# Kernel optimization log

Hardware: AMD Instinct MI355X
Metric: run time of the kernel (lower is better)

Reference implementation:

```python
"""Hybrid decoder trunk: DEPTH layers, each = macaron half-step SwiGLU FFN -> parallel gated token mixing
(stick-breaking attention | dilated sliding-window attention | sliding-window GQA with sinks) -> macaron
half-step SwiGLU FFN, every sub-layer adaLN-modulated by a per-sequence conditioning vector c; final RMSNorm.

Inputs:  x (BATCH, SEQ, D_MODEL) float32, c (BATCH, D_MODEL) float32, plus parameters (see setup_inputs).
Output:  (BATCH, SEQ, D_MODEL).
"""
import math
import jax, jax.numpy as jnp
from jax import lax
import numpy as np

D_MODEL = 1024
BATCH = 8
SEQ = 2048
DEPTH = 2

HEAD_DIM = 64
BLK = 128
H_SB = 4
DIL_PATTERNS = ((128, 1), (512, 4), (2048, 16))
H_PER_DIL = 2
H_DIL = H_PER_DIL * len(DIL_PATTERNS)
H_SWA_Q = 6
H_SWA_KV = 2
SWA_WINDOW = 128
N_BUCKETS = 32
MAX_REL_DIST = 2048
N_SOFT_HEADS = H_DIL + H_SWA_Q
D_FF = 2816
RMS_EPS = 1e-6
ADA_CHUNKS = 9
IN_SPLITS = (H_SB * HEAD_DIM, H_SB * HEAD_DIM, H_SB * HEAD_DIM,
             H_DIL * HEAD_DIM, H_DIL * HEAD_DIM, H_DIL * HEAD_DIM,
             H_SWA_Q * HEAD_DIM, H_SWA_KV * HEAD_DIM, H_SWA_KV * HEAD_DIM,
             D_MODEL, D_MODEL, D_MODEL)
D_IN = sum(IN_SPLITS)


def rmsnorm(x, g):
    xf = x.astype(jnp.float32)
    y = xf * lax.rsqrt(jnp.mean(xf * xf, axis=-1, keepdims=True) + RMS_EPS)
    return (y * g.astype(jnp.float32)).astype(x.dtype)


def swiglu(h, wg, wu, wd):
    return (jax.nn.silu(h @ wg) * (h @ wu)) @ wd


def t5_bucket(n):
    max_exact = N_BUCKETS // 2
    nf = jnp.maximum(n, 1).astype(jnp.float32)
    large = max_exact + (jnp.log(nf / max_exact) / math.log(MAX_REL_DIST / max_exact)
                         * (N_BUCKETS - max_exact)).astype(jnp.int32)
    large = jnp.minimum(large, N_BUCKETS - 1)
    return jnp.where(n < max_exact, n, large)


def band_bias(table_cols, dilation):
    rel = jnp.arange(BLK)[:, None] + BLK - jnp.arange(2 * BLK)[None, :]
    b = t5_bucket(jnp.maximum(rel, 0) * dilation)
    return jnp.transpose(table_cols[b], (2, 0, 1)).astype(jnp.float32)


def banded_attention(q, k, v, bias, max_dist, sinks=None):
    '''Causal softmax attention to keys at distance 0..max_dist (max_dist <= BLK) via banded blocks.
    q (N, L, Hk, G, Dh), k/v (N, L, Hk, Dh), bias (Hk|1, G|1, BLK, 2BLK), sinks (Hk, G) or None.
    Returns out (N, L, Hk, G, Dh) float32 and log-denominator (N, L, Hk, G).'''
    N, L, Hk, G, Dh = q.shape
    nb = L // BLK
    qb = q.reshape(N, nb, BLK, Hk, G, Dh).astype(jnp.float32)

    def band(t):
        tb = t.reshape(N, nb, BLK, Hk, Dh).astype(jnp.float32)
        prev = jnp.pad(tb, ((0, 0), (1, 0), (0, 0), (0, 0), (0, 0)))[:, :-1]
        return jnp.concatenate([prev, tb], axis=2)

    kk, vv = band(k), band(v)
    s = jnp.einsum('nbqhgd,nbkhd->nbhgqk', qb, kk) * (Dh ** -0.5) + bias
    rel = jnp.arange(BLK)[:, None] + BLK - jnp.arange(2 * BLK)[None, :]
    in_band = (rel >= 0) & (rel <= max_dist)
    key_pos = jnp.arange(nb)[:, None] * BLK - BLK + jnp.arange(2 * BLK)[None, :]
    mask = in_band[None] & (key_pos >= 0)[:, None, :]
    s = jnp.where(mask[None, :, None, None], s, -jnp.inf)
    m = jnp.max(s, axis=-1)
    if sinks is not None:
        sk = sinks.astype(jnp.float32)[None, None, :, :, None]
        m = jnp.maximum(m, sk)
    p = jnp.exp(s - m[..., None])
    denom = jnp.sum(p, axis=-1)
    if sinks is not None:
        denom = denom + jnp.exp(sk - m)
    o = jnp.einsum('nbhgqk,nbkhd->nbqhgd', p, vv) / jnp.transpose(denom, (0, 1, 4, 2, 3))[..., None]
    lse = jnp.transpose(m + jnp.log(denom), (0, 1, 4, 2, 3))
    return o.reshape(N, L, Hk, G, Dh), lse.reshape(N, L, Hk, G)


def stick_breaking_mixer(q, k, v):
    '''Strictly causal stick-breaking attention, no positional encoding. q/k/v (B, S, H, Dh).
    A[t,s] = sigmoid(z_ts) * prod_{s<j<t} (1 - sigmoid(z_tj)), evaluated in log space, 128-query blocks.'''
    Bn, S, H, Dh = q.shape
    nb = S // BLK
    kf, vf = k.astype(jnp.float32), v.astype(jnp.float32)
    qb = q.astype(jnp.float32).reshape(Bn, nb, BLK, H, Dh).transpose(1, 0, 2, 3, 4)
    key_pos = jnp.arange(S)

    def block(args):
        qblk, i = args
        z = jnp.einsum('bqhd,bkhd->bhqk', qblk, kf) * (Dh ** -0.5)
        q_pos = i * BLK + jnp.arange(BLK)
        before = key_pos[None, :] < q_pos[:, None]
        log_fail = jnp.where(before, jax.nn.log_sigmoid(-z), 0.0)
        between = lax.cumsum(log_fail, axis=3, reverse=True) - log_fail
        w = jnp.where(before, jnp.exp(jax.nn.log_sigmoid(z) + between), 0.0)
        return jnp.einsum('bhqk,bkhd->bqhd', w, vf)

    o = lax.map(block, (qb, jnp.arange(nb)))
    return o.transpose(1, 0, 2, 3, 4).reshape(Bn, S, H, Dh)


def dilated_mixer(q, k, v, rel_table):
    '''Causal dilated sliding-window attention, one (window, dilation) pair per head group.
    q/k/v (B, S, H_DIL, Dh); group outputs merged per head slot by softmax-denominator weights.
    Returns (B, S, H_PER_DIL, Dh).'''
    Bn, S = q.shape[:2]
    outs, lses = [], []
    for g, (w, d) in enumerate(DIL_PATTERNS):
        hs = slice(g * H_PER_DIL, (g + 1) * H_PER_DIL)
        Ls = S // d
        Lp = -(-Ls // BLK) * BLK

        def sub(t):
            t = t[:, :, hs].reshape(Bn, Ls, d, H_PER_DIL, HEAD_DIM).transpose(0, 2, 1, 3, 4)
            t = t.reshape(Bn * d, Ls, H_PER_DIL, HEAD_DIM)
            return jnp.pad(t, ((0, 0), (0, Lp - Ls), (0, 0), (0, 0)))

        bias = band_bias(rel_table[:, hs], d)[:, None]
        o, lse = banded_attention(sub(q)[:, :, :, None], sub(k), sub(v), bias, w // d)
        o = o[:, :Ls, :, 0].reshape(Bn, d, Ls, H_PER_DIL, HEAD_DIM).transpose(0, 2, 1, 3, 4)
        lse = lse[:, :Ls, :, 0].reshape(Bn, d, Ls, H_PER_DIL).transpose(0, 2, 1, 3)
        outs.append(o.reshape(Bn, S, H_PER_DIL, HEAD_DIM))
        lses.append(lse.reshape(Bn, S, H_PER_DIL))
    alpha = jax.nn.softmax(jnp.stack(lses), axis=0)
    return jnp.sum(alpha[..., None] * jnp.stack(outs), axis=0)


def swa_mixer(q, k, v, rel_table, sinks):
    '''Causal sliding-window GQA (window SWA_WINDOW incl. self) with per-head sinks.
    q (B, S, H_SWA_Q, Dh), k/v (B, S, H_SWA_KV, Dh).'''
    Bn, S = q.shape[:2]
    G = H_SWA_Q // H_SWA_KV
    bias = band_bias(rel_table[:, H_DIL:], 1).reshape(H_SWA_KV, G, BLK, 2 * BLK)
    o, _ = banded_attention(q.reshape(Bn, S, H_SWA_KV, G, HEAD_DIM), k, v, bias,
                            SWA_WINDOW - 1, sinks.reshape(H_SWA_KV, G))
    return o.reshape(Bn, S, H_SWA_Q, HEAD_DIM)


def setup_inputs(seed: int = 0) -> dict:
    key = jax.random.key(seed)
    ks = jax.random.split(key, 18)
    f32 = jnp.float32
    nrm = lambda k, shape, scale: jax.random.normal(k, shape, f32) * scale
    return {
        'x': nrm(ks[0], (BATCH, SEQ, D_MODEL), 1.0),
        'c': nrm(ks[1], (BATCH, D_MODEL), 1.0),
        'w_ada': nrm(ks[2], (DEPTH, D_MODEL, ADA_CHUNKS * D_MODEL), 0.5 * D_MODEL ** -0.5),
        'b_ada': nrm(ks[3], (DEPTH, ADA_CHUNKS * D_MODEL), 0.02),
        'norm_gain': 1.0 + nrm(ks[4], (DEPTH, 3, D_MODEL), 0.05),
        'w_ffn_gate': nrm(ks[5], (DEPTH, 2, D_MODEL, D_FF), D_MODEL ** -0.5),
        'w_ffn_up': nrm(ks[6], (DEPTH, 2, D_MODEL, D_FF), D_MODEL ** -0.5),
        'w_ffn_down': nrm(ks[7], (DEPTH, 2, D_FF, D_MODEL), D_FF ** -0.5),
        'w_in': nrm(ks[8], (DEPTH, D_MODEL, D_IN), D_MODEL ** -0.5),
        'w_br_sb': nrm(ks[9], (DEPTH, H_SB * HEAD_DIM, D_MODEL), (H_SB * HEAD_DIM) ** -0.5),
        'w_br_dil': nrm(ks[10], (DEPTH, H_PER_DIL * HEAD_DIM, D_MODEL), (H_PER_DIL * HEAD_DIM) ** -0.5),
        'w_br_swa': nrm(ks[11], (DEPTH, H_SWA_Q * HEAD_DIM, D_MODEL), (H_SWA_Q * HEAD_DIM) ** -0.5),
        'w_out': nrm(ks[12], (DEPTH, D_MODEL, D_MODEL), D_MODEL ** -0.5),
        'sinks': nrm(ks[13], (DEPTH, H_SWA_Q), 0.5),
        'rel_bias': nrm(ks[14], (N_BUCKETS, N_SOFT_HEADS), 0.5),
        'final_gain': 1.0 + nrm(ks[15], (D_MODEL,), 0.05),
    }


def reference(x, c, w_ada, b_ada, norm_gain, w_ffn_gate, w_ffn_up, w_ffn_down, w_in,
              w_br_sb, w_br_dil, w_br_swa, w_out, sinks, rel_bias, final_gain):
    Bn, S, _ = x.shape
    split_idx = np.cumsum(IN_SPLITS)[:-1].tolist()
    heads = lambda t: t.reshape(Bn, S, -1, HEAD_DIM)
    for l in range(DEPTH):
        mod = (jax.nn.silu(c) @ w_ada[l] + b_ada[l]).reshape(Bn, 3, 3, D_MODEL)[:, :, :, None, :]

        def pre(xx, j):
            return rmsnorm(xx, norm_gain[l, j]) * (1 + mod[:, j, 1]) + mod[:, j, 0]

        h = pre(x, 0)
        x = x + 0.5 * mod[:, 0, 2] * swiglu(h, w_ffn_gate[l, 0], w_ffn_up[l, 0], w_ffn_down[l, 0])

        h = pre(x, 1)
        (q_sb, k_sb, v_sb, q_dil, k_dil, v_dil, q_swa, k_swa, v_swa,
         g_sb, g_dil, g_swa) = jnp.split(h @ w_in[l], split_idx, axis=-1)
        o_sb = stick_breaking_mixer(heads(q_sb), heads(k_sb), heads(v_sb)).reshape(Bn, S, -1).astype(x.dtype)
        o_dil = dilated_mixer(heads(q_dil), heads(k_dil), heads(v_dil), rel_bias).reshape(Bn, S, -1).astype(x.dtype)
        o_swa = swa_mixer(heads(q_swa), heads(k_swa), heads(v_swa), rel_bias, sinks[l]).reshape(Bn, S, -1).astype(x.dtype)
        merged = (jax.nn.sigmoid(g_sb) * (o_sb @ w_br_sb[l])
                  + jax.nn.sigmoid(g_dil) * (o_dil @ w_br_dil[l])
                  + jax.nn.sigmoid(g_swa) * (o_swa @ w_br_swa[l]))
        x = x + mod[:, 1, 2] * (merged @ w_out[l])

        h = pre(x, 2)
        x = x + 0.5 * mod[:, 2, 2] * swiglu(h, w_ffn_gate[l, 1], w_ffn_up[l, 1], w_ffn_down[l, 1])
    return rmsnorm(x, final_gain)
```

## Files before the change

### kernel.hip

```cpp
#include <hip/hip_runtime.h>
#include <cstdio>
#include <cstdint>

#define LAS __attribute__((address_space(3)))
typedef unsigned short bf16;
typedef float f32x4 __attribute__((ext_vector_type(4)));
typedef unsigned u32x2 __attribute__((ext_vector_type(2)));
typedef unsigned u32x4 __attribute__((ext_vector_type(4)));

constexpr int D = 1024, BATCH = 8, SEQ = 2048, M = BATCH * SEQ, DEPTH = 2, HD = 64;
constexpr int DFF = 2816, DIN = 5632, NADA = 9216;
constexpr int C_QSB = 0, C_KSB = 256, C_VSB = 512, C_QDIL = 768, C_KDIL = 1152, C_VDIL = 1536, C_QSWA = 1920, C_KSWA = 2304, C_VSWA = 2432, C_GATE = 2560;
constexpr int OC = 768;
constexpr float RMS_EPS = 1e-6f;
constexpr float QSCALE = 0.125f * 1.4426950408889634f;
constexpr float LOG2E = 1.4426950408889634f;
constexpr int NTHREADS = 512;

constexpr size_t MiB = 1u << 20;
constexpr size_t WS_CTL = 0, WS_MOD = 65536, ZERO_BYTES = 655360;
constexpr size_t WS_SS = 1 * MiB, WS_SW = MiB + MiB / 2, WS_SW_END = WS_SW + (size_t)DEPTH * 3 * BATCH * DIN * 4;
constexpr size_t WS_W = 4 * MiB, WS_H = 52 * MiB, WS_OCAT = 84 * MiB, WS_BIG = 108 * MiB, WS_H2 = 284 * MiB, WS_END = 316 * MiB;
static_assert(WS_MOD + (size_t)DEPTH * BATCH * NADA * 4 <= ZERO_BYTES && WS_SS + 7 * (size_t)M * 4 <= WS_SW && WS_SW_END <= WS_W, "ws map");

enum { I_X = 0, I_C, I_WADA, I_BADA, I_NG, I_WG, I_WU, I_WD, I_WIN, I_WBSB, I_WBDIL, I_WBSWA, I_WOUT, I_SINKS, I_RELB, I_FG };

struct Args { const float* in[16]; float* out; unsigned char* ws; int ph_lo, ph_hi; };

__device__ __forceinline__ unsigned f2bf(float f) { unsigned u = __builtin_bit_cast(unsigned, f); return (u + 0x7fffu + ((u >> 16) & 1u)) >> 16; }
__device__ __forceinline__ float bf2f(unsigned b) { return __builtin_bit_cast(float, b << 16); }
__device__ __forceinline__ unsigned pk2(float lo, float hi) { return f2bf(lo) | (f2bf(hi) << 16); }
__device__ __forceinline__ float wave_sum(float v) {
#pragma unroll
    for (int o = 1; o < 64; o <<= 1) v += __shfl_xor(v, o);
    return v;
}
__device__ __forceinline__ float sigmoidf_(float x) { return 1.0f / (1.0f + __expf(-x)); }

struct Frame {
    LAS unsigned char* lds;
    int tid, lane, wave, G, wg;
    const float* in[16];
    float* X;
    float* mod;
    float* SS;
    float* SW;
    bf16 *H, *H2, *OCAT, *QKVG, *ACT;
    unsigned char* ws;
};

__device__ __forceinline__ const float* modp(const Frame& F, int l, int b, int j, int t) { return F.mod + ((size_t)(l * BATCH + b) * NADA) + (j * 3 + t) * D; }

__device__ __forceinline__ float silu_f(float g) { return g * __builtin_amdgcn_rcpf(1.0f + __expf(-g)); }
__device__ __forceinline__ float sigm_f(float g) { return __builtin_amdgcn_rcpf(1.0f + __expf(-g)); }

__device__ __forceinline__ void ph_adaln(Frame& F) {
    { f32x4* z = (f32x4*)(F.ws + WS_SS); const int nz = (int)((WS_SW_END - WS_SS) / 16); for (int i = F.wg * NTHREADS + F.tid; i < nz; i += F.G * NTHREADS) z[i] = (f32x4){0.f, 0.f, 0.f, 0.f}; }
    LAS float* sc = (LAS float*)F.lds; LAS float* red = sc + 8 * 256;
    const float* c = F.in[I_C]; const float* W = F.in[I_WADA]; const float* bb = F.in[I_BADA];
    for (int it = F.wg; it < DEPTH * 36 * 4; it += F.G) {
        const int kq = it & 3, nb = (it >> 2) % 36, l = it / 144;
        for (int i = F.tid; i < 8 * 256; i += NTHREADS) { const float cv = c[(i >> 8) * D + kq * 256 + (i & 255)]; sc[i] = cv * sigm_f(cv); }
        __syncthreads();
        f32x4 acc[8];
#pragma unroll
        for (int b = 0; b < 8; ++b) acc[b] = (f32x4){0.f, 0.f, 0.f, 0.f};
        const float* wp = W + ((size_t)l * D + kq * 256 + F.wave * 32) * NADA + nb * 256 + 4 * F.lane;
#pragma unroll 4
        for (int kk = 0; kk < 32; ++kk) { const f32x4 wv = *(const f32x4*)(wp + (size_t)kk * NADA);
#pragma unroll
            for (int b = 0; b < 8; ++b) acc[b] += sc[b * 256 + F.wave * 32 + kk] * wv; }
#pragma unroll
        for (int b = 0; b < 8; ++b) *(LAS f32x4*)(red + (F.wave * 8 + b) * 256 + 4 * F.lane) = acc[b];
        __syncthreads();
        { const int b = F.tid >> 6, c4 = (F.tid & 63) * 4; f32x4 sum = (f32x4){0.f, 0.f, 0.f, 0.f};
#pragma unroll
          for (int w = 0; w < 8; ++w) sum += *(const LAS f32x4*)(red + (w * 8 + b) * 256 + c4);
          if (kq == 0) sum += *(const f32x4*)(bb + l * NADA + nb * 256 + c4);
          float* dst = F.mod + (size_t)(l * BATCH + b) * NADA + nb * 256 + c4;
          atomicAdd(dst + 0, sum.x); atomicAdd(dst + 1, sum.y); atomicAdd(dst + 2, sum.z); atomicAdd(dst + 3, sum.w); }
        __syncthreads();
    }
}

__device__ __forceinline__ void ph_prep0(Frame& F) {
    const float* xin = F.in[I_X]; const float* g = F.in[I_NG];
    const int gw = F.wg * (NTHREADS / 64) + F.wave, NGW = F.G * (NTHREADS / 64);
    for (int m = gw; m < M; m += NGW) {
        const int b = m / SEQ; const float* sc = modp(F, 0, b, 0, 1);
        const f32x4* xr = (const f32x4*)(xin + (size_t)m * D) + F.lane;
        f32x4 v[4]; float s = 0.f;
#pragma unroll
        for (int i = 0; i < 4; ++i) { v[i] = xr[64 * i]; s += (v[i].x * v[i].x + v[i].y * v[i].y) + (v[i].z * v[i].z + v[i].w * v[i].w); }
        s = wave_sum(s);
        if (F.lane == 0) F.SS[m] = s;
        u32x2* o = (u32x2*)(F.H + (size_t)m * D) + F.lane;
#pragma unroll
        for (int i = 0; i < 4; ++i) {
            const int c0 = 4 * F.lane + 256 * i; const f32x4 gg = *(const f32x4*)(g + c0), ss = *(const f32x4*)(sc + c0);
            const f32x4 y = v[i] * gg * (1.0f + ss);
            u32x2 w; w.x = pk2(y.x, y.y); w.y = pk2(y.z, y.w); o[64 * i] = w;
        }
    }
}
__device__ __forceinline__ void ph_final(Frame& F) {
    const float* g = F.in[I_FG];
    const int gw = F.wg * (NTHREADS / 64) + F.wave, NGW = F.G * (NTHREADS / 64);
    for (int m = gw; m < M; m += NGW) {
        f32x4* xr = (f32x4*)(F.X + (size_t)m * D) + F.lane;
        f32x4 v[4]; float s = 0.f;
#pragma unroll
        for (int i = 0; i < 4; ++i) { v[i] = xr[64 * i]; s += (v[i].x * v[i].x + v[i].y * v[i].y) + (v[i].z * v[i].z + v[i].w * v[i].w); }
        const float rstd = 1.0f / sqrtf(wave_sum(s) * (1.f / D) + RMS_EPS);
#pragma unroll
        for (int i = 0; i < 4; ++i) { const f32x4 gg = *(const f32x4*)(g + 4 * F.lane + 256 * i); xr[64 * i] = v[i] * rstd * gg; }
    }
}

__device__ __forceinline__ int t5_bucket(int n) {
    if (n < 16) return n;
    int b = 16;
    b += (n >= 22); b += (n >= 30); b += (n >= 40); b += (n >= 54); b += (n >= 73); b += (n >= 99); b += (n >= 134); b += (n >= 182);
    b += (n >= 246); b += (n >= 332); b += (n >= 450); b += (n >= 609); b += (n >= 825); b += (n >= 1117); b += (n >= 1513); b += (n >= 2048);
    return b > 31 ? 31 : b;
}
constexpr size_t WO_GU0 = 0, WO_D0 = 11 * MiB, WO_GU1 = 16 * MiB + MiB / 2, WO_D1 = 27 * MiB + MiB / 2, WO_IN = 33 * MiB, WO_BR = 44 * MiB, WO_OUT = 45 * MiB + MiB / 2;
static_assert(WS_W + WO_OUT + 2 * MiB <= WS_H, "weight copies fit below H");
__host__ __device__ __forceinline__ int perm32(int rho) { const int n = rho >> 4, i = rho & 15; return 8 * (i >> 2) + 4 * n + (i & 3); }

template <bool SW>
__device__ __forceinline__ void cv_item(const float* src, int Nsrc, int srccol, bf16* dst, int Kd, int prow0, int ks0, int kd0, LAS float* scr, int lane, const float* shift, float* sw) {
#pragma unroll 8
    for (int i = 0; i < 32; ++i) { const int kk = 2 * i + (lane >> 5); scr[kk * 33 + (lane & 31)] = src[(size_t)(ks0 + kk) * Nsrc + srccol]; }
    LAS float* sh = scr + 64 * 33;
    if (SW) {
#pragma unroll
        for (int i = 0; i < 8; ++i) sh[i * 64 + lane] = shift[(size_t)i * NADA + ks0 + lane];
    }
    asm volatile("s_waitcnt lgkmcnt(0)" ::: "memory");
    const int c = lane & 7;
#pragma unroll
    for (int j = 0; j < 4; ++j) { const int n = (lane >> 3) + 8 * j; const LAS float* sp = scr + (8 * c) * 33 + n;
        u32x4 o; o.x = pk2(sp[0 * 33], sp[1 * 33]); o.y = pk2(sp[2 * 33], sp[3 * 33]); o.z = pk2(sp[4 * 33], sp[5 * 33]); o.w = pk2(sp[6 * 33], sp[7 * 33]);
        *(u32x4*)(dst + (size_t)(prow0 + n) * Kd + kd0 + 8 * c) = o; }
    if (SW) {
        const int n = lane & 31, bh = lane >> 5; float acc[4] = {0.f, 0.f, 0.f, 0.f};
#pragma unroll 4
        for (int k4 = 0; k4 < 16; ++k4) { const float t0 = scr[(4 * k4) * 33 + n], t1 = scr[(4 * k4 + 1) * 33 + n], t2 = scr[(4 * k4 + 2) * 33 + n], t3 = scr[(4 * k4 + 3) * 33 + n];
#pragma unroll
            for (int b4 = 0; b4 < 4; ++b4) { const f32x4 sv = *(const LAS f32x4*)(sh + (bh * 4 + b4) * 64 + 4 * k4); acc[b4] += (t0 * sv.x + t1 * sv.y) + (t2 * sv.z + t3 * sv.w); } }
#pragma unroll
        for (int b4 = 0; b4 < 4; ++b4) atomicAdd(sw + (size_t)(bh * 4 + b4) * DIN + prow0 + n, acc[b4]);
    }
    asm volatile("s_waitcnt lgkmcnt(0)" ::: "memory");
}
__device__ __forceinline__ void ph_convert(Frame& F, int l) {
    LAS float* scr = (LAS float*)(F.lds + F.wave * 16384);
    const int gw = F.wg * (NTHREADS / 64) + F.wave, NGW = F.G * (NTHREADS / 64);
    unsigned char* wb = F.ws + WS_W;
    constexpr int I_GU = 16 * 176, I_D = 44 * 32, I_IN = 16 * 176, I_B0 = 4 * 32, I_B1 = 2 * 32, I_B2 = 6 * 32, I_O = 16 * 32;
    constexpr int NIT = 2 * I_GU + 2 * I_D + I_IN + I_B0 + I_B1 + I_B2 + I_O;
    const int r = F.lane & 31;
    const float* shl = F.mod + (size_t)l * BATCH * NADA;
    float* swl = F.SW + (size_t)l * 3 * BATCH * DIN;
    for (int it = gw; it < NIT; it += NGW) {
        int x = it;
        if (x < 2 * I_GU) { const int f = x / I_GU; x %= I_GU; const int kb = x / 176, nb = x % 176, p0 = nb * 32, t = p0 >> 8, bj = (p0 >> 7) & 1, wc = (p0 >> 5) & 3;
            const float* src = F.in[bj ? I_WU : I_WG] + (size_t)(l * 2 + f) * D * DFF;
            cv_item<true>(src, DFF, 128 * t + 32 * wc + perm32(r), (bf16*)(wb + (f ? WO_GU1 : WO_GU0)), D, p0, kb * 64, kb * 64, scr, F.lane, shl + (f ? 6 : 0) * D, swl + (f ? 2 : 0) * BATCH * DIN); continue; }
        x -= 2 * I_GU;
        if (x < I_IN) { const int kb = x / 176, nb = x % 176;
            cv_item<true>(F.in[I_WIN] + (size_t)l * D * DIN, DIN, nb * 32 + perm32(r), (bf16*)(wb + WO_IN), D, nb * 32, kb * 64, kb * 64, scr, F.lane, shl + 3 * D, swl + BATCH * DIN); continue; }
        x -= I_IN;
        if (x < 2 * I_D) { const int f = x / I_D; x %= I_D; const int kb = x / 32, nb = x % 32;
            cv_item<false>(F.in[I_WD] + (size_t)(l * 2 + f) * DFF * D, D, nb * 32 + r, (bf16*)(wb + (f ? WO_D1 : WO_D0)), DFF, nb * 32, kb * 64, kb * 64, scr, F.lane, nullptr, nullptr); continue; }
        x -= 2 * I_D;
        if (x < I_B0) { const int kb = x / 32, nb = x % 32;
            cv_item<false>(F.in[I_WBSB] + (size_t)l * 256 * D, D, nb * 32 + perm32(r), (bf16*)(wb + WO_BR), OC, nb * 32, kb * 64, kb * 64, scr, F.lane, nullptr, nullptr); continue; }
        x -= I_B0;
        if (x < I_B1) { const int kb = x / 32, nb = x % 32;
            cv_item<false>(F.in[I_WBDIL] + (size_t)l * 128 * D, D, nb * 32 + perm32(r), (bf16*)(wb + WO_BR), OC, nb * 32, kb * 64, 256 + kb * 64, scr, F.lane, nullptr, nullptr); continue; }
        x -= I_B1;
        if (x < I_B2) { const int kb = x / 32, nb = x % 32;
            cv_item<false>(F.in[I_WBSWA] + (size_t)l * 384 * D, D, nb * 32 + perm32(r), (bf16*)(wb + WO_BR), OC, nb * 32, kb * 64, 384 + kb * 64, scr, F.lane, nullptr, nullptr); continue; }
        x -= I_B2;
        { const int kb = x / 32, nb = x % 32;
            cv_item<false>(F.in[I_WOUT] + (size_t)l * D * D, D, nb * 32 + r, (bf16*)(wb + WO_OUT), D, nb * 32, kb * 64, kb * 64, scr, F.lane, nullptr, nullptr); }
    }
}

namespace pg8 {
typedef short bf16x8 __attribute__((ext_vector_type(8)));
constexpr int BM = 256, BK = 64, HALF = 128, HTB = HALF * BK * 2, STAGE_BYTES = 8 * HTB, NXCD = 8, WGM = 8;
__host__ __device__ __forceinline__ int lds_byte(int r, int c) { const int st = (r >> 4) * 2 + (c >> 5), rr = r & 15, cc = c & 31, ob = rr * 64 + cc * 2; return st * 1024 + (ob ^ (((ob >> 9) & 1) << 5)); }
__host__ __device__ __forceinline__ void stage_rc(int b, int& R, int& C) { const int st = b / 1024, sb = b % 1024, swz = sb ^ (((sb >> 9) & 1) << 5); R = (st >> 1) * 16 + swz / 64; C = (st & 1) * 32 + (swz % 64) / 2; }
struct Unit { int pm, pn, br; };
struct Gemm { const bf16* A; const bf16* Bt; int ld; };
template <int NBR> struct StaticOrderT {
    int nM, nN, nwg, G, c;
    __device__ void init(int M_, int N_, int G_, int c_) { nM = M_ / BM; nN = N_ / BM; nwg = nM * nN; G = G_; c = c_; }
    __device__ bool next(int i, Unit& u) const {
        const long L = (long)(i / NBR) * G + c; if (L >= nwg) return false;
        int wgid = (int)L; { const int q = nwg / NXCD, r = nwg % NXCD, xcd = wgid % NXCD, off = wgid / NXCD; wgid = (xcd < r ? xcd * (q + 1) : r * (q + 1) + (xcd - r) * q) + off; }
        const int nig = WGM * nN, gid = wgid / nig, fm = gid * WGM, gsz = (nM - fm) < WGM ? (nM - fm) : WGM;
        u.pm = fm + ((wgid % nig) % gsz); u.pn = (wgid % nig) / gsz; u.br = i % NBR; return true;
    }
};
struct OrderK : StaticOrderT<1> {
    int ntiles;
    __device__ __forceinline__ int nt(const Unit&) const { return ntiles; }
    __device__ __forceinline__ int kofs(const Unit&) const { return 0; }
};
struct OrderBr : StaticOrderT<3> {
    __device__ __forceinline__ int nt(const Unit& u) const { return u.br == 0 ? 4 : (u.br == 1 ? 2 : 6); }
    __device__ __forceinline__ int kofs(const Unit& u) const { return u.br == 0 ? 0 : (u.br == 1 ? 256 : 384); }
};

template <class Epi, class Sched, bool ALIGN_EPI, bool SP2>
__device__ __forceinline__ void gemm_phase(LAS unsigned char* lds, const Gemm g, const Sched& S, const Epi& E) {
    const int tid = threadIdx.x, wid = __builtin_amdgcn_readfirstlane(tid >> 6), lane = tid & 63, wr = wid >> 2, wc = wid & 3, fr = lane & 15, fq = lane >> 4;
    const int LD = g.ld;
    unsigned voff[2];
#pragma unroll
    for (int i = 0; i < 2; ++i) { int R, C; stage_rc(tid * 16 + i * 8192, R, C); voff[i] = (unsigned)(R * LD + C) * 2u; }
    const size_t kstep = (size_t)(BK * 2);
    const size_t hstep = (size_t)HALF * LD * 2;
    const size_t tstep = 2 * hstep;
    const unsigned ldsw = (unsigned)wid * 1024u;
    const int aoff = lds_byte(wr * 64 + fr, fq * 8), boff = lds_byte(wc * 32 + fr, fq * 8);
#define PG8_SA(b, h) (((b) * 2 + (h)) * HTB)
#define PG8_SB(b, h) ((4 + (b) * 2 + (h)) * HTB)
#define PG8_STAGE(bufoff, gbase) do { _Pragma("unroll") for (int _i = 0; _i < 2; ++_i) \
        __builtin_amdgcn_global_load_lds((const unsigned*)((const char*)(gbase) + voff[_i]), (LAS unsigned*)(lds + (bufoff) + ldsw + _i * 8192), 16, 0, 0); } while (0)
#define PG8_LDA(dst, b, h) do { _Pragma("unroll") for (int m = 0; m < 4; ++m) _Pragma("unroll") for (int k = 0; k < 2; ++k) dst[m][k] = *(const LAS bf16x8*)(lds + PG8_SA(b, h) + aoff + m * 2048 + k * 1024); } while (0)
#define PG8_LDB(dst, b, h) do { _Pragma("unroll") for (int n = 0; n < 2; ++n) _Pragma("unroll") for (int k = 0; k < 2; ++k) dst[n][k] = *(const LAS bf16x8*)(lds + PG8_SB(b, h) + boff + n * 2048 + k * 1024); } while (0)
#define PG8_MMA(ai, bj, At, Bt) do { __builtin_amdgcn_s_setprio(1); _Pragma("unroll") for (int m = 0; m < 4; ++m) _Pragma("unroll") for (int n = 0; n < 2; ++n) _Pragma("unroll") for (int k = 0; k < 2; ++k) \
        acc[ai][bj][m][n] = __builtin_amdgcn_mfma_f32_16x16x32_bf16(Bt[n][k], At[m][k], acc[ai][bj][m][n], 0, 0, 0); __builtin_amdgcn_s_setprio(0); } while (0)
#define PG8_WAIT_V(n) asm volatile("s_waitcnt vmcnt(" #n ")" ::: "memory")
#define PG8_WAIT_L(n) asm volatile("s_waitcnt lgkmcnt(" #n ")" ::: "memory")
#define PG8_BAR __builtin_amdgcn_s_barrier()
#define PG8_SCHED __builtin_amdgcn_sched_barrier(0)
#define PG8_ZERO() do { _Pragma("unroll") for (int a_ = 0; a_ < 2; ++a_) _Pragma("unroll") for (int b_ = 0; b_ < 2; ++b_) _Pragma("unroll") for (int m_ = 0; m_ < 4; ++m_) _Pragma("unroll") for (int n_ = 0; n_ < 2; ++n_) acc[a_][b_][m_][n_] = (f32x4){0.f, 0.f, 0.f, 0.f}; } while (0)
    Unit cur, nxt; int ui = 0;
    if (!S.next(0, cur)) return;
    f32x4 acc[2][2][4][2];
    PG8_ZERO();
    bf16x8 At[4][2], B0[2][2], B1[2][2];
    const char* cA = (const char*)g.A + (size_t)cur.pm * tstep + (size_t)S.kofs(cur) * 2; const char* cB = (const char*)g.Bt + (size_t)cur.pn * tstep + (size_t)S.kofs(cur) * 2;
    if constexpr (SP2) {
        PG8_STAGE(PG8_SB(0, 0), cB); PG8_STAGE(PG8_SB(0, 1), cB + hstep); PG8_STAGE(PG8_SA(0, 0), cA); PG8_STAGE(PG8_SA(0, 1), cA + hstep);
        if (wr == 1) PG8_BAR;
        PG8_WAIT_V(2); PG8_BAR;
        PG8_STAGE(PG8_SB(1, 0), cB + kstep); PG8_STAGE(PG8_SA(1, 0), cA + kstep); PG8_STAGE(PG8_SB(1, 1), cB + hstep + kstep);
        PG8_WAIT_V(6); PG8_BAR;
    } else {
        PG8_STAGE(PG8_SB(0, 0), cB); PG8_STAGE(PG8_SA(0, 0), cA); PG8_STAGE(PG8_SB(0, 1), cB + hstep); PG8_STAGE(PG8_SA(0, 1), cA + hstep);
        if (wr == 1) PG8_BAR;
        PG8_WAIT_V(4); PG8_BAR;
        PG8_STAGE(PG8_SB(1, 0), cB + kstep); PG8_STAGE(PG8_SA(1, 0), cA + kstep); PG8_STAGE(PG8_SB(1, 1), cB + hstep + kstep);
        PG8_WAIT_V(6); PG8_BAR;
    }
    for (;;) {
        const bool has_next = S.next(ui + 1, nxt);
        const char* nA = has_next ? (const char*)g.A + (size_t)nxt.pm * tstep + (size_t)S.kofs(nxt) * 2 : cA; const char* nB = has_next ? (const char*)g.Bt + (size_t)nxt.pn * tstep + (size_t)S.kofs(nxt) * 2 : cB;
        const int nt = S.nt(cur);
        for (int t = 0; t < nt; t += 2) {
            const bool last = (t == nt - 2);
            const char* a1 = cA + (size_t)(t + 1) * kstep;
            const char* a2 = last ? nA : cA + (size_t)(t + 2) * kstep; const char* b2 = last ? nB : cB + (size_t)(t + 2) * kstep;
            const char* a3 = a2 + kstep; const char* b3 = b2 + kstep;
            if constexpr (SP2) {
            PG8_LDB(B0, 0, 0); PG8_LDB(B1, 0, 1); PG8_SCHED; PG8_LDA(At, 0, 0); PG8_STAGE(PG8_SA(1, 1), a1 + hstep);
            PG8_WAIT_V(8); PG8_WAIT_L(0); PG8_BAR; PG8_MMA(0, 0, At, B0); PG8_MMA(0, 1, At, B1); PG8_BAR; PG8_SCHED;
            PG8_LDA(At, 0, 1); PG8_STAGE(PG8_SB(0, 0), b2); PG8_STAGE(PG8_SB(0, 1), b2 + hstep); PG8_STAGE(PG8_SA(0, 0), a2);
            PG8_WAIT_V(8); PG8_WAIT_L(0); PG8_BAR; PG8_MMA(1, 0, At, B0); PG8_MMA(1, 1, At, B1); PG8_BAR; PG8_SCHED;
            PG8_LDB(B0, 1, 0); PG8_LDB(B1, 1, 1); PG8_SCHED; PG8_LDA(At, 1, 0); PG8_STAGE(PG8_SA(0, 1), a2 + hstep);
            PG8_WAIT_V(8); PG8_WAIT_L(0); PG8_BAR; PG8_MMA(0, 0, At, B0); PG8_MMA(0, 1, At, B1); PG8_BAR; PG8_SCHED;
            PG8_LDA(At, 1, 1); PG8_STAGE(PG8_SB(1, 0), b3); PG8_STAGE(PG8_SB(1, 1), b3 + hstep); PG8_STAGE(PG8_SA(1, 0), a3);
            PG8_WAIT_V(8); PG8_WAIT_L(0); PG8_BAR; PG8_MMA(1, 0, At, B0); PG8_MMA(1, 1, At, B1); PG8_BAR; PG8_SCHED;
            } else {
            PG8_LDB(B0, 0, 0); PG8_SCHED; PG8_LDA(At, 0, 0); PG8_STAGE(PG8_SA(1, 1), a1 + hstep);
            PG8_WAIT_L(8); PG8_BAR; PG8_WAIT_L(0); PG8_MMA(0, 0, At, B0); PG8_BAR; PG8_SCHED;
            PG8_LDB(B1, 0, 1); PG8_STAGE(PG8_SB(0, 0), b2);
            PG8_BAR; PG8_WAIT_L(0); PG8_MMA(0, 1, At, B1); PG8_BAR;
            PG8_LDA(At, 0, 1); PG8_STAGE(PG8_SA(0, 0), a2);
            PG8_BAR; PG8_WAIT_L(0); PG8_MMA(1, 0, At, B0); PG8_BAR; PG8_SCHED;
            PG8_STAGE(PG8_SB(0, 1), b2 + hstep);
            PG8_WAIT_V(6); PG8_BAR; PG8_MMA(1, 1, At, B1); PG8_BAR;
            PG8_LDB(B0, 1, 0); PG8_SCHED; PG8_LDA(At, 1, 0); PG8_STAGE(PG8_SA(0, 1), a2 + hstep);
            PG8_WAIT_L(8); PG8_BAR; PG8_WAIT_L(0); PG8_MMA(0, 0, At, B0); PG8_BAR; PG8_SCHED;
            PG8_LDB(B1, 1, 1); PG8_STAGE(PG8_SB(1, 0), b3);
            PG8_BAR; PG8_WAIT_L(0); PG8_MMA(0, 1, At, B1); PG8_BAR;
            PG8_LDA(At, 1, 1); PG8_STAGE(PG8_SA(1, 0), a3);
            PG8_BAR; PG8_WAIT_L(0); PG8_MMA(1, 0, At, B0); PG8_BAR; PG8_SCHED;
            PG8_STAGE(PG8_SB(1, 1), b3 + hstep);
            PG8_WAIT_V(6); PG8_BAR; PG8_MMA(1, 1, At, B1); PG8_BAR;
            }
        }
        if constexpr (ALIGN_EPI) { if (wr == 0) PG8_BAR; }
        const bool keep = E(acc, cur, wr, wc, fr, fq);
        if (!has_next) break;
        if (!keep) PG8_ZERO();
        cur = nxt; cA = nA; cB = nB; ++ui;
        if constexpr (ALIGN_EPI) { if (wr == 1) PG8_BAR; }
    }
    PG8_WAIT_V(0);
    if constexpr (!ALIGN_EPI) { if (wr == 0) PG8_BAR; }
    PG8_BAR;
#undef PG8_SA
#undef PG8_SB
#undef PG8_STAGE
#undef PG8_LDA
#undef PG8_LDB
#undef PG8_MMA
#undef PG8_WAIT_V
#undef PG8_WAIT_L
#undef PG8_BAR
#undef PG8_SCHED
#undef PG8_ZERO
}

template <bool NEXT, bool HALFCS> struct EpiXupd {
    const float* xin; float* xout; const float* gate0;
    bf16* hout; const float* ng; const float* nscale0; float* ss;
    __device__ __forceinline__ bool operator()(f32x4 (&acc)[2][2][4][2], const Unit& u, int wr, int wc, int fr, int fq) const {
        const float* const xin = this->xin; float* const xout = this->xout; const float* const gate0 = this->gate0; constexpr float cs = HALFCS ? 0.5f : 1.0f;
        bf16* const hout = this->hout; const float* const ng = this->ng; const float* const nscale0 = this->nscale0; float* const ss = this->ss;
        const int row0 = u.pm * BM + wr * 64 + fr, col0 = u.pn * BM + wc * 32 + 4 * fq; const int b = u.pm >> 3;
        const float* gp = gate0 + (size_t)b * NADA + col0;
        f32x4 cv[2][2], gs[2][2];
#pragma unroll
        for (int bj = 0; bj < 2; ++bj)
#pragma unroll
            for (int n = 0; n < 2; ++n) { cv[bj][n] = *(const f32x4*)(gp + bj * HALF + n * 16) * cs;
                if (NEXT) gs[bj][n] = *(const f32x4*)(ng + col0 + bj * HALF + n * 16) * (1.0f + *(const f32x4*)(nscale0 + (size_t)b * NADA + col0 + bj * HALF + n * 16)); }
#pragma unroll
        for (int ai = 0; ai < 2; ++ai)
#pragma unroll
            for (int m = 0; m < 4; ++m) { const int row = row0 + ai * HALF + m * 16; const size_t off = (size_t)row * D + col0; float sq = 0.f;
#pragma unroll
                for (int bj = 0; bj < 2; ++bj)
#pragma unroll
                    for (int n = 0; n < 2; ++n) { const f32x4 xv = *(const f32x4*)(xin + off + bj * HALF + n * 16); const f32x4 xn = xv + cv[bj][n] * acc[ai][bj][m][n];
                        *(f32x4*)(xout + off + bj * HALF + n * 16) = xn;
                        if (NEXT) { sq += (xn.x * xn.x + xn.y * xn.y) + (xn.z * xn.z + xn.w * xn.w); const f32x4 hv = xn * gs[bj][n];
                            u32x2 w; w.x = pk2(hv.x, hv.y); w.y = pk2(hv.z, hv.w); *(u32x2*)(hout + off + bj * HALF + n * 16) = w; } }
                if (NEXT) { sq += __shfl_xor(sq, 16); sq += __shfl_xor(sq, 32); if (fq == 0) atomicAdd(ss + row, sq); } }
        return false;
    }
};
struct EpiSwiglu {
    bf16* act; const float* ss; const float* sw0;
    __device__ __forceinline__ bool operator()(f32x4 (&acc)[2][2][4][2], const Unit& u, int wr, int wc, int fr, int fq) const {
        const int row0 = u.pm * BM + wr * 64 + fr, col0 = u.pn * HALF + wc * 32 + 8 * fq;
        const float* sp = sw0 + (size_t)(u.pm >> 3) * DIN + u.pn * BM + wc * 32 + 4 * fq;
        f32x4 sv[2][2];
#pragma unroll
        for (int bj = 0; bj < 2; ++bj)
#pragma unroll
            for (int n = 0; n < 2; ++n) sv[bj][n] = *(const f32x4*)(sp + bj * HALF + n * 16);
#pragma unroll
        for (int ai = 0; ai < 2; ++ai)
#pragma unroll
            for (int m = 0; m < 4; ++m) {
                const int row = row0 + ai * HALF + m * 16; const float rs = __builtin_amdgcn_rsqf(ss[row] * (1.0f / D) + RMS_EPS);
                const f32x4 g0 = acc[ai][0][m][0] * rs + sv[0][0], g1 = acc[ai][0][m][1] * rs + sv[0][1], u0 = acc[ai][1][m][0] * rs + sv[1][0], u1 = acc[ai][1][m][1] * rs + sv[1][1];
                u32x4 w;
                w.x = pk2(silu_f(g0[0]) * u0[0], silu_f(g0[1]) * u0[1]); w.y = pk2(silu_f(g0[2]) * u0[2], silu_f(g0[3]) * u0[3]);
                w.z = pk2(silu_f(g1[0]) * u1[0], silu_f(g1[1]) * u1[1]); w.w = pk2(silu_f(g1[2]) * u1[2], silu_f(g1[3]) * u1[3]);
                *(u32x4*)(act + (size_t)row * DFF + col0) = w;
            }
        return false;
    }
};
struct EpiQkvg {
    bf16* out; const float* ss; const float* sw0;
    __device__ __forceinline__ bool operator()(f32x4 (&acc)[2][2][4][2], const Unit& u, int wr, int wc, int fr, int fq) const {
        const int row0 = u.pm * BM + wr * 64 + fr;
        const float* sp = sw0 + (size_t)(u.pm >> 3) * DIN + u.pn * BM + wc * 32 + 4 * fq;
        float rs[2][4];
#pragma unroll
        for (int ai = 0; ai < 2; ++ai)
#pragma unroll
            for (int m = 0; m < 4; ++m) rs[ai][m] = __builtin_amdgcn_rsqf(ss[row0 + ai * HALF + m * 16] * (1.0f / D) + RMS_EPS);
#pragma unroll
        for (int bj = 0; bj < 2; ++bj) {
            const int c = u.pn * BM + bj * HALF;
            const bool isq = (c < C_KSB) || (c >= C_QDIL && c < C_KDIL) || (c >= C_QSWA && c < C_KSWA), isg = c >= C_GATE;
            const int col0 = c + wc * 32 + 8 * fq;
            const f32x4 s0 = *(const f32x4*)(sp + bj * HALF), s1 = *(const f32x4*)(sp + bj * HALF + 16);
#pragma unroll
            for (int ai = 0; ai < 2; ++ai)
#pragma unroll
                for (int m = 0; m < 4; ++m) {
                    f32x4 v0 = acc[ai][bj][m][0] * rs[ai][m] + s0, v1 = acc[ai][bj][m][1] * rs[ai][m] + s1;
                    if (isq) { v0 = v0 * QSCALE; v1 = v1 * QSCALE; }
                    if (isg) {
#pragma unroll
                        for (int e = 0; e < 4; ++e) { v0[e] = sigm_f(v0[e]); v1[e] = sigm_f(v1[e]); } }
                    u32x4 w; w.x = pk2(v0[0], v0[1]); w.y = pk2(v0[2], v0[3]); w.z = pk2(v1[0], v1[1]); w.w = pk2(v1[2], v1[3]);
                    *(u32x4*)(out + (size_t)(row0 + ai * HALF + m * 16) * DIN + col0) = w;
                }
        }
        return false;
    }
};
struct EpiBranch {
    const bf16* gates;
    bf16* out;
    __device__ __forceinline__ bool operator()(f32x4 (&acc)[2][2][4][2], const Unit& u, int wr, int wc, int fr, int fq) const {
        const int row0 = u.pm * BM + wr * 64 + fr; const int br = u.br;
#pragma unroll
        for (int ai = 0; ai < 2; ++ai)
#pragma unroll
            for (int m = 0; m < 4; ++m)
#pragma unroll
                for (int bj = 0; bj < 2; ++bj) {
                    const int row = row0 + ai * HALF + m * 16, col0 = u.pn * BM + bj * HALF + wc * 32 + 8 * fq;
                    const u32x4 sc = *(const u32x4*)(gates + (size_t)row * DIN + br * D + col0);
                    float f[8] = {bf2f(sc.x & 0xffffu), bf2f(sc.x >> 16), bf2f(sc.y & 0xffffu), bf2f(sc.y >> 16), bf2f(sc.z & 0xffffu), bf2f(sc.z >> 16), bf2f(sc.w & 0xffffu), bf2f(sc.w >> 16)};
                    if (br < 2) {
                        const u32x4 sn = *(const u32x4*)(gates + (size_t)row * DIN + (br + 1) * D + col0);
                        const float d[8] = {bf2f(sn.x & 0xffffu), bf2f(sn.x >> 16), bf2f(sn.y & 0xffffu), bf2f(sn.y >> 16), bf2f(sn.z & 0xffffu), bf2f(sn.z >> 16), bf2f(sn.w & 0xffffu), bf2f(sn.w >> 16)};
#pragma unroll
                        for (int e = 0; e < 8; ++e) f[e] = f[e] * __builtin_amdgcn_rcpf(fmaxf(d[e], 1e-30f));
                    }
                    f32x4 v0 = acc[ai][bj][m][0], v1 = acc[ai][bj][m][1];
                    v0[0] *= f[0]; v0[1] *= f[1]; v0[2] *= f[2]; v0[3] *= f[3]; v1[0] *= f[4]; v1[1] *= f[5]; v1[2] *= f[6]; v1[3] *= f[7];
                    if (br < 2) { acc[ai][bj][m][0] = v0; acc[ai][bj][m][1] = v1; }
                    else { u32x4 w; w.x = pk2(v0[0], v0[1]); w.y = pk2(v0[2], v0[3]); w.z = pk2(v1[0], v1[1]); w.w = pk2(v1[2], v1[3]); *(u32x4*)(out + (size_t)row * D + col0) = w; }
                }
        return br < 2;
    }
};
}

template <bool NEXT, bool HALFCS>
__device__ __forceinline__ void ph_xupd(Frame& F, const bf16* A, int K, const bf16* Bt, const float* xin, float* xout, bf16* hout, int l, int j, int nl, int nj) {
    pg8::Gemm g{A, Bt, K}; pg8::OrderK S; S.init(M, D, F.G, F.wg); S.ntiles = K / 64;
    const float* gate0 = F.mod + (size_t)l * BATCH * NADA + (j * 3 + 2) * D;
    pg8::EpiXupd<NEXT, HALFCS> E{xin, xout, gate0, NEXT ? hout : nullptr, NEXT ? F.in[I_NG] + (nl * 3 + nj) * D : nullptr, NEXT ? F.mod + (size_t)nl * BATCH * NADA + (nj * 3 + 1) * D : nullptr, NEXT ? F.SS + (size_t)(nl * 3 + nj) * M : nullptr};
    pg8::gemm_phase<pg8::EpiXupd<NEXT, HALFCS>, pg8::OrderK, false, true>(F.lds, g, S, E);
}
__device__ __forceinline__ void ph_ffn_up(Frame& F, const bf16* A, const bf16* Bt, int l, int j) {
    pg8::Gemm g{A, Bt, D}; pg8::OrderK S; S.init(M, 2 * DFF, F.G, F.wg); S.ntiles = D / 64;
    pg8::EpiSwiglu E{F.ACT, F.SS + (size_t)(l * 3 + j) * M, F.SW + (size_t)(l * 3 + j) * BATCH * DIN};
    pg8::gemm_phase<pg8::EpiSwiglu, pg8::OrderK, true, true>(F.lds, g, S, E);
}
__device__ __forceinline__ void ph_inproj(Frame& F, int l) {
    pg8::Gemm g{F.H, (const bf16*)(F.ws + WS_W + WO_IN), D}; pg8::OrderK S; S.init(M, DIN, F.G, F.wg); S.ntiles = D / 64;
    pg8::EpiQkvg E{F.QKVG, F.SS + (size_t)(l * 3 + 1) * M, F.SW + (size_t)(l * 3 + 1) * BATCH * DIN};
    pg8::gemm_phase<pg8::EpiQkvg, pg8::OrderK, true, true>(F.lds, g, S, E);
}
__device__ __forceinline__ void ph_branch(Frame& F) {
    pg8::Gemm g{F.OCAT, (const bf16*)(F.ws + WS_W + WO_BR), OC}; pg8::OrderBr S; S.init(M, D, F.G, F.wg);
    pg8::EpiBranch E{F.QKVG + C_GATE, F.H};
    pg8::gemm_phase<pg8::EpiBranch, pg8::OrderBr, true, true>(F.lds, g, S, E);
}

namespace att {
typedef float f32x16 __attribute__((ext_vector_type(16)));
typedef short bf16x8 __attribute__((ext_vector_type(8)));
typedef short s16x4 __attribute__((ext_vector_type(4)));
typedef short v4i16_t __attribute__((ext_vector_type(4)));
constexpr int KP = 144, LW_K = 0, LW_V = 4608, LW_F = 8704, LW_BYTES = 9216, LDS_BTAB = 8 * LW_BYTES, BT_PITCH = 132;
#define ATT_FENCE() asm volatile("" ::: "memory")
__device__ __forceinline__ int crow(int r, int h) { return (r & 3) + 8 * (r >> 2) + 4 * h; }
__device__ __forceinline__ s16x4 vtr(const LAS unsigned char* p) { return __builtin_bit_cast(s16x4, __builtin_amdgcn_ds_read_tr16_b64_v4i16((LAS v4i16_t*)p)); }
__device__ __forceinline__ float swap_other(float x, int hh) { auto rr = __builtin_amdgcn_permlane32_swap(__float_as_uint(x), __float_as_uint(x), false, false); return __uint_as_float(hh ? rr[0] : rr[1]); }

struct KVRegs { u32x4 k[4], v[4]; };
__device__ __forceinline__ void kv_issue(KVRegs& R, const bf16* base, int kcol, int vcol, const int (&tok)[4], int lane) {
#pragma unroll
    for (int i = 0; i < 4; ++i) { const bf16* pr = base + (size_t)tok[i] * DIN + (lane & 7) * 8; R.k[i] = *(const u32x4*)(pr + kcol); R.v[i] = *(const u32x4*)(pr + vcol); }
}
__device__ __forceinline__ void kv_write(LAS unsigned char* wl, const KVRegs& R, int lane) {
    const int row = lane >> 3, ch = lane & 7;
    ATT_FENCE();
#pragma unroll
    for (int i = 0; i < 4; ++i) { *(LAS u32x4*)(wl + LW_K + (row + 8 * i) * KP + ch * 16) = R.k[i]; *(LAS u32x4*)(wl + LW_V + (ch >> 2) * 2048 + (row + 8 * i) * 64 + (ch & 3) * 16) = R.v[i]; }
    ATT_FENCE();
}
__device__ __forceinline__ f32x16 qk_tile(const LAS unsigned char* wl, const bf16x8 (&qf)[4], int lane) {
    const LAS unsigned char* kp = wl + LW_K + (lane & 31) * KP + (lane >> 5) * 16;
    f32x16 S = {};
#pragma unroll
    for (int d0 = 0; d0 < 4; ++d0) { const bf16x8 kf = *(const LAS bf16x8*)(kp + d0 * 32); S = __builtin_amdgcn_mfma_f32_32x32x16_bf16(kf, qf[d0], S, 0, 0, 0); }
    return S;
}
__device__ __forceinline__ void pv_tile(const LAS unsigned char* wl, const float (&w)[16], f32x16& o0, f32x16& o1, int lane) {
    const int hh = lane >> 5;
    const LAS unsigned char* vp = wl + LW_V + ((lane >> 4) & 1) * 32 + (lane & 3) * 8 + (4 * hh + ((lane & 15) >> 2)) * 64;
#pragma unroll
    for (int s2 = 0; s2 < 2; ++s2) {
        u32x4 pw; pw.x = pk2(w[8 * s2 + 0], w[8 * s2 + 1]); pw.y = pk2(w[8 * s2 + 2], w[8 * s2 + 3]); pw.z = pk2(w[8 * s2 + 4], w[8 * s2 + 5]); pw.w = pk2(w[8 * s2 + 6], w[8 * s2 + 7]);
        const bf16x8 pa = __builtin_bit_cast(bf16x8, pw);
#pragma unroll
        for (int dh = 0; dh < 2; ++dh) {
            const s16x4 lo = vtr(vp + dh * 2048 + s2 * 1024), hi = vtr(vp + dh * 2048 + s2 * 1024 + 512);
            const bf16x8 vf = {lo[0], lo[1], lo[2], lo[3], hi[0], hi[1], hi[2], hi[3]};
            if (dh == 0) o0 = __builtin_amdgcn_mfma_f32_32x32x16_bf16(pa, vf, o0, 0, 0, 0); else o1 = __builtin_amdgcn_mfma_f32_32x32x16_bf16(pa, vf, o1, 0, 0, 0);
        }
    }
}
__device__ __forceinline__ void store_o(LAS unsigned char* wl, const f32x16& o0, const f32x16& o1, float qscale, bf16* dst, const int (&qtok)[4], int lane) {
    const int r = lane & 31, hh = lane >> 5;
    LAS float* fs = (LAS float*)(wl + LW_F); LAS unsigned short* stg = (LAS unsigned short*)(wl + LW_K);
    ATT_FENCE();
    if (hh == 0) fs[r] = qscale;
    ATT_FENCE();
#pragma unroll
    for (int gi = 0; gi < 4; ++gi) { const f32x4 sc = *(const LAS f32x4*)(fs + 8 * gi + 4 * hh);
#pragma unroll
        for (int e = 0; e < 4; ++e) { const int q = 8 * gi + 4 * hh + e; stg[q * 64 + r] = (unsigned short)f2bf(o0[4 * gi + e] * sc[e]); stg[q * 64 + 32 + r] = (unsigned short)f2bf(o1[4 * gi + e] * sc[e]); } }
    ATT_FENCE();
#pragma unroll
    for (int i = 0; i < 4; ++i) { const int row = (lane >> 3) + 8 * i; const u32x4 v = *(const LAS u32x4*)(stg + row * 64 + (lane & 7) * 8); *(u32x4*)(dst + (size_t)qtok[i] * OC + (lane & 7) * 8) = v; }
    ATT_FENCE();
}

__device__ __forceinline__ void sb_item(const bf16* qkvg, bf16* ocat, int b, int h, int qt, LAS unsigned char* wl, int lane) {
    const int r = lane & 31, hh = lane >> 5; const bf16* base = qkvg + (size_t)b * SEQ * DIN;
    bf16x8 qf[4];
#pragma unroll
    for (int d0 = 0; d0 < 4; ++d0) qf[d0] = *(const bf16x8*)(base + (size_t)(qt * 32 + r) * DIN + C_QSB + h * HD + 16 * d0 + 8 * hh);
    f32x16 o0 = {}, o1 = {}; float carry = 1.0f;
    for (int kt = qt; kt >= 0; --kt) {
        int tok[4];
#pragma unroll
        for (int i = 0; i < 4; ++i) tok[i] = kt * 32 + (lane >> 3) + 8 * i;
        KVRegs R; kv_issue(R, base, C_KSB + h * HD, C_VSB + h * HD, tok, lane); kv_write(wl, R, lane);
        const f32x16 S = qk_tile(wl, qf, lane);
        float f[16], be[16];
#pragma unroll
        for (int g = 0; g < 16; ++g) { const float e = __builtin_amdgcn_exp2f(fminf(S[g], 80.f)); const float fr = __builtin_amdgcn_rcpf(1.0f + e); f[g] = fr; be[g] = e * fr; }
        if (kt == qt) {
#pragma unroll
            for (int g = 0; g < 16; ++g) { const bool valid = crow(g, hh) < r; f[g] = valid ? f[g] : 1.0f; be[g] = valid ? be[g] : 0.0f; }
        }
        float X[16], T0[4], T1[4];
#pragma unroll
        for (int gi = 0; gi < 4; ++gi) { const float L3 = f[4 * gi + 3], L2 = f[4 * gi + 2] * L3, L1 = f[4 * gi + 1] * L2, L0 = f[4 * gi] * L1;
            X[4 * gi + 3] = 1.0f; X[4 * gi + 2] = L3; X[4 * gi + 1] = L2; X[4 * gi] = L1;
            auto rr = __builtin_amdgcn_permlane32_swap(__float_as_uint(L0), __float_as_uint(L0), false, false); T0[gi] = __uint_as_float(rr[0]); T1[gi] = __uint_as_float(rr[1]); }
        float E[4]; E[3] = carry; E[2] = E[3] * (T0[3] * T1[3]); E[1] = E[2] * (T0[2] * T1[2]); E[0] = E[1] * (T0[1] * T1[1]); carry = E[0] * (T0[0] * T1[0]);
        float w[16];
#pragma unroll
        for (int g = 0; g < 16; ++g) { const float eg = hh ? E[g >> 2] : E[g >> 2] * T1[g >> 2]; w[g] = be[g] * (eg * X[g]); }
        pv_tile(wl, w, o0, o1, lane);
        if (__all(carry < 1.2e-38f)) break;
    }
    int qtok[4];
#pragma unroll
    for (int i = 0; i < 4; ++i) qtok[i] = qt * 32 + (lane >> 3) + 8 * i;
    store_o(wl, o0, o1, 1.0f, ocat + (size_t)b * SEQ * OC + h * HD, qtok, lane);
}

struct BandState { float m, l; f32x16 o0, o1; };
__device__ __forceinline__ void band_group(BandState& st, const bf16* base, int qtok, int qcol, int kcol, int vcol, int d, int sstep, int P0, int kres, int NT, int maxd,
                                           const LAS float* bt, LAS unsigned char* wl, int lane) {
    const int r = lane & 31, hh = lane >> 5;
    LAS float* fs = (LAS float*)(wl + LW_F);
    bf16x8 qf[4];
#pragma unroll
    for (int d0 = 0; d0 < 4; ++d0) qf[d0] = *(const bf16x8*)(base + (size_t)qtok * DIN + qcol + 16 * d0 + 8 * hh);
    for (int c = 0; c < NT; ++c) {
        const int idx0 = P0 - 128 + 32 * c;
        if (idx0 + 31 < 0) continue;
        int tok[4];
#pragma unroll
        for (int i = 0; i < 4; ++i) { const int ix = idx0 + (lane >> 3) + 8 * i; const int tk = kres + d * (ix < 0 ? 0 : ix); tok[i] = tk > SEQ - 1 ? SEQ - 1 : tk; }
        KVRegs R; kv_issue(R, base, kcol, vcol, tok, lane); kv_write(wl, R, lane);
        const f32x16 S = qk_tile(wl, qf, lane);
        float sc[16]; bool valid[16]; float mx = -1e30f;
#pragma unroll
        for (int g = 0; g < 16; ++g) { const int k = crow(g, hh), rel = sstep * r + 128 - 32 * c - k; valid[g] = (rel >= 0) && (rel <= maxd) && (idx0 + k >= 0);
            const int ri = rel < 0 ? 0 : (rel > 128 ? 128 : rel); sc[g] = S[g] + bt[ri]; mx = fmaxf(mx, valid[g] ? sc[g] : -1e30f); }
        mx = fmaxf(mx, swap_other(mx, hh));
        if (__any(mx > st.m + 8.0f)) {
            const float mn = fmaxf(st.m, mx), fsc = __builtin_amdgcn_exp2f(st.m - mn); st.l *= fsc; st.m = mn;
            ATT_FENCE(); if (hh == 0) fs[r] = fsc; ATT_FENCE();
#pragma unroll
            for (int gi = 0; gi < 4; ++gi) { const f32x4 fv = *(const LAS f32x4*)(fs + 8 * gi + 4 * hh);
#pragma unroll
                for (int e = 0; e < 4; ++e) { st.o0[4 * gi + e] *= fv[e]; st.o1[4 * gi + e] *= fv[e]; } }
            ATT_FENCE();
        }
        float w[16]; float ls = 0.f;
#pragma unroll
        for (int g = 0; g < 16; ++g) { w[g] = valid[g] ? __builtin_amdgcn_exp2f(sc[g] - st.m) : 0.0f; ls += w[g]; }
        st.l += ls;
        pv_tile(wl, w, st.o0, st.o1, lane);
    }
}
}

__device__ __forceinline__ void ph_attn(Frame& F, int l) {
    using namespace att;
    LAS float* btab = (LAS float*)(F.lds + LDS_BTAB);
    const float* relb = F.in[I_RELB];
    for (int idx = F.tid; idx < 12 * 129; idx += NTHREADS) { const int head = idx / 129, rel = idx % 129; const int dd = head < 2 ? 1 : (head < 4 ? 4 : (head < 6 ? 16 : 1));
        btab[head * BT_PITCH + rel] = relb[t5_bucket(rel * dd) * 12 + head] * LOG2E; }
    __syncthreads();
    LAS unsigned char* wl = F.lds + F.wave * LW_BYTES;
    const int lane = F.lane, r = lane & 31, hh = lane >> 5;
    const int gw = F.wg * (NTHREADS / 64) + F.wave, NGW = F.G * (NTHREADS / 64);
    for (int it = gw; it < 1024 + 2048 + 3072; it += NGW) {
        if (it < 1024) {
            const int b = it >> 7, slot = (it >> 6) & 1, r16 = (it >> 2) & 15, i0 = (it & 3) * 32;
            const bf16* base = F.QKVG + (size_t)b * SEQ * DIN; const int qtok = r16 + 16 * (i0 + r);
            BandState st; st.m = -1e30f; st.l = 0.f; st.o0 = f32x16{}; st.o1 = f32x16{};
            band_group(st, base, qtok, C_QDIL + (4 + slot) * HD, C_KDIL + (4 + slot) * HD, C_VDIL + (4 + slot) * HD, 16, 1, i0, r16, 5, 128, btab + (4 + slot) * BT_PITCH, wl, lane);
            band_group(st, base, qtok, C_QDIL + (2 + slot) * HD, C_KDIL + (2 + slot) * HD, C_VDIL + (2 + slot) * HD, 4, 4, (r16 >> 2) + 4 * i0, r16 & 3, 8, 128, btab + (2 + slot) * BT_PITCH, wl, lane);
            band_group(st, base, qtok, C_QDIL + slot * HD, C_KDIL + slot * HD, C_VDIL + slot * HD, 1, 16, r16 + 16 * i0, 0, 20, 128, btab + slot * BT_PITCH, wl, lane);
            const float lt = st.l + swap_other(st.l, hh);
            int qt4[4];
#pragma unroll
            for (int i = 0; i < 4; ++i) qt4[i] = r16 + 16 * (i0 + (lane >> 3) + 8 * i);
            store_o(wl, st.o0, st.o1, 1.0f / lt, F.OCAT + (size_t)b * SEQ * OC + 256 + slot * HD, qt4, lane);
        } else if (it < 3072) {
            const int x = it - 1024, qt = 63 - (x >> 5), b = (x & 31) >> 2, h = x & 3;
            sb_item(F.QKVG, F.OCAT, b, h, qt, wl, lane);
        } else {
            const int x = it - 3072, hq = x % 6, qt = (x / 6) % 64, b = x / 384, kv = hq / 3;
            const bf16* base = F.QKVG + (size_t)b * SEQ * DIN;
            const float sk = F.in[I_SINKS][l * 6 + hq] * LOG2E;
            BandState st; st.m = sk; st.l = 0.f; st.o0 = f32x16{}; st.o1 = f32x16{};
            band_group(st, base, qt * 32 + r, C_QSWA + hq * HD, C_KSWA + kv * HD, C_VSWA + kv * HD, 1, 1, qt * 32, 0, 5, 127, btab + (6 + hq) * BT_PITCH, wl, lane);
            const float lt = st.l + swap_other(st.l, hh) + __builtin_amdgcn_exp2f(sk - st.m);
            int qt4[4];
#pragma unroll
            for (int i = 0; i < 4; ++i) qt4[i] = qt * 32 + (lane >> 3) + 8 * i;
            store_o(wl, st.o0, st.o1, 1.0f / lt, F.OCAT + (size_t)b * SEQ * OC + 384 + hq * HD, qt4, lane);
        }
    }
}

#define XB_TMO      128
#define XB_XCNT(j)  (256  + 64 * (j))
#define XB_XSUB(j)  (1280 + 64 * (j))
#define XB_XGEN(j)  (2304 + 64 * (j))
#define XB_TOP      3328
#define XB_TOPGEN   3392
#define XCD_BAR_WORDS 3456
#define XB_SPIN_CAP (1u << 18)
__device__ __forceinline__ unsigned xb_ld(unsigned* p)              { return __hip_atomic_load(p, __ATOMIC_RELAXED, __HIP_MEMORY_SCOPE_AGENT); }
__device__ __forceinline__ unsigned xb_add(unsigned* p, unsigned v) { return __hip_atomic_fetch_add(p, v, __ATOMIC_RELAXED, __HIP_MEMORY_SCOPE_AGENT); }
__device__ __forceinline__ unsigned xb_xcc_id() { return (unsigned)__builtin_amdgcn_s_getreg((3 << 11) | 20) & 0xFu; }
#define XB_SPIN(cond, bar) do { unsigned _sp = 0; while (cond) { __builtin_amdgcn_s_sleep(1); \
    if ((++_sp & 255u) == 0u) { if (xb_ld(&(bar)[XB_TMO])) break; if (_sp > XB_SPIN_CAP) { atomicAdd(&(bar)[XB_TMO], 1u); break; } } } } while (0)
struct XcdBarrier { unsigned* bar; unsigned x; volatile LAS unsigned* st; };
__device__ __forceinline__ XcdBarrier xcd_barrier_post(unsigned* bar, volatile LAS unsigned* st) {
    XcdBarrier b; b.bar = bar; b.x = xb_xcc_id(); b.st = st;
    if (threadIdx.x == 0) (void)xb_add(&bar[XB_XCNT(b.x)], 1u);
    return b;
}
__device__ __forceinline__ void xcd_barrier_complete(unsigned* bar, unsigned x, unsigned& nloc, unsigned& nx) {
    const unsigned G = gridDim.x * gridDim.y * gridDim.z;
    unsigned sum, cnt, mine, sp = 0u;
    for (;;) {
        sum = 0u; cnt = 0u; mine = 0u;
#pragma unroll
        for (unsigned j = 0; j < 16; ++j) { const unsigned c = xb_ld(&bar[XB_XCNT(j)]); sum += c; cnt += (c > 0u) ? 1u : 0u; mine = (j == x) ? c : mine; }
        if (sum == G) break;
        __builtin_amdgcn_s_sleep(1);
        if ((++sp & 255u) == 0u) { if (xb_ld(&bar[XB_TMO])) break; if (sp > XB_SPIN_CAP) { atomicAdd(&bar[XB_TMO], 1u); break; } }
    }
    nloc = mine > 0u ? mine : 1u; nx = cnt > 0u ? cnt : 1u;
}
__device__ __forceinline__ void xcd_barrier(const XcdBarrier& b) {
    asm volatile("s_waitcnt vmcnt(0)" ::: "memory");
    __syncthreads();
    if (threadIdx.x == 0) {
        unsigned* bar = b.bar;
        __builtin_amdgcn_s_waitcnt(0);
        unsigned nloc = b.st[0], nx = b.st[1];
        if (nloc == 0u) { xcd_barrier_complete(bar, b.x, nloc, nx); b.st[0] = nloc; b.st[1] = nx; }
        const unsigned old = xb_add(&bar[XB_XSUB(b.x)], 1u);
        const unsigned gen = old / nloc;
        if (old + 1u == (gen + 1u) * nloc) {
            __builtin_amdgcn_fence(__ATOMIC_RELEASE, "agent");
            asm volatile("s_waitcnt vmcnt(0)" ::: "memory");
            const unsigned og = xb_add(&bar[XB_TOP], 1u);
            const unsigned tg = og / nx;
            if (og + 1u == (tg + 1u) * nx) xb_add(&bar[XB_TOPGEN], 1u);
            else XB_SPIN(xb_ld(&bar[XB_TOPGEN]) == tg, bar);
            __builtin_amdgcn_fence(__ATOMIC_ACQUIRE, "agent");
            xb_add(&bar[XB_XGEN(b.x)], 1u);
            asm volatile("s_waitcnt vmcnt(0)" ::: "memory");
        } else {
            XB_SPIN(xb_ld(&bar[XB_XGEN(b.x)]) == gen, bar);
            __builtin_amdgcn_fence(__ATOMIC_ACQUIRE, "agent");
            asm volatile("s_waitcnt vmcnt(0)" ::: "memory");
        }
    }
    __syncthreads();
}

#ifndef MK_ONE_LAUNCH
#define MK_ONE_LAUNCH 1
#endif
constexpr int NPHASE = 20;
constexpr int RING_BYTES = 131072, MISC_OFF = RING_BYTES + 320, LDS_BYTES = 147456;
static_assert(XCD_BAR_WORDS * 4 <= (int)WS_MOD && att::LDS_BTAB + 12 * att::BT_PITCH * 4 <= RING_BYTES, "maps");

__global__ void __launch_bounds__(NTHREADS, 2) mk_fwd(Args a) {
    extern __shared__ __attribute__((aligned(16))) unsigned char lds[];
    Frame F;
    F.lds = (LAS unsigned char*)lds; F.tid = threadIdx.x; F.lane = F.tid & 63; F.wave = __builtin_amdgcn_readfirstlane(F.tid >> 6); F.G = gridDim.x; F.wg = blockIdx.x;
#pragma unroll
    for (int i = 0; i < 16; ++i) F.in[i] = a.in[i];
    F.X = a.out; F.ws = a.ws; F.mod = (float*)(a.ws + WS_MOD); F.SS = (float*)(a.ws + WS_SS); F.SW = (float*)(a.ws + WS_SW); F.H = (bf16*)(a.ws + WS_H); F.H2 = (bf16*)(a.ws + WS_H2); F.OCAT = (bf16*)(a.ws + WS_OCAT); F.QKVG = (bf16*)(a.ws + WS_BIG); F.ACT = (bf16*)(a.ws + WS_BIG);
    volatile LAS unsigned* MISC = (volatile LAS unsigned*)(F.lds + MISC_OFF);
    if (F.tid < 32) MISC[F.tid] = 0u;
    __syncthreads();
    const int lo = a.ph_lo, hi = a.ph_hi;
    XcdBarrier bar; bar.bar = (unsigned*)(a.ws + WS_CTL); bar.x = 0; bar.st = nullptr;
    if (hi - lo > 1) bar = xcd_barrier_post((unsigned*)(a.ws + WS_CTL), MISC + 8);
    unsigned char* const wb = a.ws + WS_W;
#define PHASE(k, ...) do { if (lo <= (k) && (k) < hi) { __VA_ARGS__; if ((k) + 1 < hi) xcd_barrier(bar); } } while (0)
#define LAYER(l, XIN0, P) \
    PHASE((P) + 0, ph_ffn_up(F, F.H, (const bf16*)(wb + WO_GU0), (l), 0)); \
    PHASE((P) + 1, ph_xupd<true, true>(F, F.ACT, DFF, (const bf16*)(wb + WO_D0), (XIN0), F.X, F.H, (l), 0, (l), 1)); \
    PHASE((P) + 2, ph_inproj(F, (l))); \
    PHASE((P) + 3, ph_attn(F, (l))); \
    PHASE((P) + 4, ph_branch(F)); \
    PHASE((P) + 5, ph_xupd<true, false>(F, F.H, D, (const bf16*)(wb + WO_OUT), F.X, F.X, F.H2, (l), 1, (l), 2)); \
    PHASE((P) + 6, ph_ffn_up(F, F.H2, (const bf16*)(wb + WO_GU1), (l), 2)); \
    PHASE((P) + 7, ph_xupd<((l) + 1 < DEPTH), true>(F, F.ACT, DFF, (const bf16*)(wb + WO_D1), F.X, F.X, F.H, (l), 2, (l) + 1, 0))
    PHASE(0, ph_adaln(F));
    PHASE(1, ph_convert(F, 0); ph_prep0(F));
    LAYER(0, F.in[I_X], 2);
    PHASE(10, ph_convert(F, 1));
    LAYER(1, F.X, 11);
    PHASE(NPHASE - 1, ph_final(F));
#undef LAYER
#undef PHASE
}

extern "C" void kernel_launch(void* const* d_in, const int* in_sizes, int n_in, void* d_out, int out_size, void* d_ws, size_t ws_size, hipStream_t stream) {
    static int grid = 0;
    if (grid == 0) {
        if (n_in != 16 || in_sizes[0] != M * D || out_size != M * D || ws_size < WS_END) { fprintf(stderr, "kernel_launch: unexpected shapes (n_in %d, in0 %d, out %d, ws %zu)\n", n_in, n_in > 0 ? in_sizes[0] : -1, out_size, ws_size); grid = -1; return; }
        int dev = 0, cus = 0, per_cu = 0;
        if (hipGetDevice(&dev) != hipSuccess || hipDeviceGetAttribute(&cus, hipDeviceAttributeMultiprocessorCount, dev) != hipSuccess) { grid = -1; return; }
        if (hipFuncSetAttribute((const void*)mk_fwd, hipFuncAttributeMaxDynamicSharedMemorySize, LDS_BYTES) != hipSuccess) { fprintf(stderr, "kernel_launch: hipFuncSetAttribute failed\n"); grid = -1; return; }
        if (hipOccupancyMaxActiveBlocksPerMultiprocessor(&per_cu, (const void*)mk_fwd, NTHREADS, LDS_BYTES) != hipSuccess || per_cu < 1) { fprintf(stderr, "kernel_launch: occupancy query reports %d workgroups per CU\n", per_cu); (void)hipGetLastError(); grid = -1; return; }
        grid = cus;
    }
    if (grid < 0) return;
    Args a{};
    for (int i = 0; i < 16; ++i) a.in[i] = (const float*)d_in[i];
    a.out = (float*)d_out; a.ws = (unsigned char*)d_ws;
#if MK_ONE_LAUNCH
    (void)hipMemsetAsync((char*)d_ws + WS_CTL, 0, ZERO_BYTES, stream);
    a.ph_lo = 0; a.ph_hi = NPHASE;
    hipLaunchKernelGGL(mk_fwd, dim3(grid), dim3(NTHREADS), LDS_BYTES, stream, a);
#else
    for (int ph = 0; ph < NPHASE; ++ph) { a.ph_lo = ph; a.ph_hi = ph + 1; hipLaunchKernelGGL(mk_fwd, dim3(grid), dim3(NTHREADS), LDS_BYTES, stream, a); }
#endif
}
```

Measured before the change: 2.112 ms.

## Prefetch attention KV tiles, split GEMM tail tiles, restructure epilogues and wave assignment

Several independent changes land together. Attention loops now double-buffer K/V register loads one tile ahead, and the relative-bias table is padded with -inf sentinels so validity masks can be dropped. Waves are split between dilated items and stick-breaking/SWA items, and the GEMM scheduler can split a partial last wave into half-M tiles to balance the tail. GEMM epilogues are reordered to batch global loads before use, pk2 uses a hardware bf16 convert, and the WGM grouping changes from 8 to 4. These target latency stalls and load imbalance, at the cost of more register pressure and more complex control flow.

```diff
diff --git a/kernel.hip b/kernel.hip
--- a/kernel.hip
+++ b/kernel.hip
@@ -29,7 +29,8 @@
 
 __device__ __forceinline__ unsigned f2bf(float f) { unsigned u = __builtin_bit_cast(unsigned, f); return (u + 0x7fffu + ((u >> 16) & 1u)) >> 16; }
 __device__ __forceinline__ float bf2f(unsigned b) { return __builtin_bit_cast(float, b << 16); }
-__device__ __forceinline__ unsigned pk2(float lo, float hi) { return f2bf(lo) | (f2bf(hi) << 16); }
+typedef float f32x2_t __attribute__((ext_vector_type(2))); typedef __bf16 bf16x2_t __attribute__((ext_vector_type(2)));
+__device__ __forceinline__ unsigned pk2(float lo, float hi) { const f32x2_t v = {lo, hi}; const bf16x2_t b = __builtin_convertvector(v, bf16x2_t); return __builtin_bit_cast(unsigned, b); }
 __device__ __forceinline__ float wave_sum(float v) {
 #pragma unroll
     for (int o = 1; o < 64; o <<= 1) v += __shfl_xor(v, o);
@@ -191,17 +192,24 @@
 
 namespace pg8 {
 typedef short bf16x8 __attribute__((ext_vector_type(8)));
-constexpr int BM = 256, BK = 64, HALF = 128, HTB = HALF * BK * 2, STAGE_BYTES = 8 * HTB, NXCD = 8, WGM = 8;
+constexpr int BM = 256, BK = 64, HALF = 128, HTB = HALF * BK * 2, STAGE_BYTES = 8 * HTB, NXCD = 8, WGM = 4;
 __host__ __device__ __forceinline__ int lds_byte(int r, int c) { const int st = (r >> 4) * 2 + (c >> 5), rr = r & 15, cc = c & 31, ob = rr * 64 + cc * 2; return st * 1024 + (ob ^ (((ob >> 9) & 1) << 5)); }
 __host__ __device__ __forceinline__ void stage_rc(int b, int& R, int& C) { const int st = b / 1024, sb = b % 1024, swz = sb ^ (((sb >> 9) & 1) << 5); R = (st >> 1) * 16 + swz / 64; C = (st & 1) * 32 + (swz % 64) / 2; }
-struct Unit { int pm, pn, br; };
+struct Unit { int pm, pn, br, hf; };
 struct Gemm { const bf16* A; const bf16* Bt; int ld; };
 template <int NBR> struct StaticOrderT {
-    int nM, nN, nwg, G, c;
-    __device__ void init(int M_, int N_, int G_, int c_) { nM = M_ / BM; nN = N_ / BM; nwg = nM * nN; G = G_; c = c_; }
+    int nM, nN, nwg, G, c; bool split;
+    __device__ void init(int M_, int N_, int G_, int c_, bool split_ = false) { nM = M_ / BM; nN = N_ / BM; nwg = nM * nN; G = G_; c = c_; split = split_; }
     __device__ bool next(int i, Unit& u) const {
-        const long L = (long)(i / NBR) * G + c; if (L >= nwg) return false;
-        int wgid = (int)L; { const int q = nwg / NXCD, r = nwg % NXCD, xcd = wgid % NXCD, off = wgid / NXCD; wgid = (xcd < r ? xcd * (q + 1) : r * (q + 1) + (xcd - r) * q) + off; }
+        const int ti = i / NBR, full = nwg / G, R = nwg - full * G;
+        int wgid; u.hf = 0;
+        if (ti < full) wgid = ti * G + c;
+        else if (ti == full && R > 0) {
+            if (split && 2 * R <= G) { const int t = 8 * (c >> 4) + (c & 7);
+                if (t >= R) return false; wgid = full * G + t; u.hf = 1 + ((c >> 3) & 1); }
+            else { if (c >= R) return false; wgid = full * G + c; } }
+        else return false;
+        { const int q = nwg / NXCD, r = nwg % NXCD, xcd = wgid % NXCD, off = wgid / NXCD; wgid = (xcd < r ? xcd * (q + 1) : r * (q + 1) + (xcd - r) * q) + off; }
         const int nig = WGM * nN, gid = wgid / nig, fm = gid * WGM, gsz = (nM - fm) < WGM ? (nM - fm) : WGM;
         u.pm = fm + ((wgid % nig) % gsz); u.pn = (wgid % nig) / gsz; u.br = i % NBR; return true;
     }
@@ -246,7 +254,7 @@
     f32x4 acc[2][2][4][2];
     PG8_ZERO();
     bf16x8 At[4][2], B0[2][2], B1[2][2];
-    const char* cA = (const char*)g.A + (size_t)cur.pm * tstep + (size_t)S.kofs(cur) * 2; const char* cB = (const char*)g.Bt + (size_t)cur.pn * tstep + (size_t)S.kofs(cur) * 2;
+    const char* cA = (const char*)g.A + (size_t)cur.pm * tstep + (size_t)S.kofs(cur) * 2 + (cur.hf == 2 ? hstep : 0); const char* cB = (const char*)g.Bt + (size_t)cur.pn * tstep + (size_t)S.kofs(cur) * 2;
     if constexpr (SP2) {
         PG8_STAGE(PG8_SB(0, 0), cB); PG8_STAGE(PG8_SB(0, 1), cB + hstep); PG8_STAGE(PG8_SA(0, 0), cA); PG8_STAGE(PG8_SA(0, 1), cA + hstep);
         if (wr == 1) PG8_BAR;
@@ -262,8 +270,8 @@
     }
     for (;;) {
         const bool has_next = S.next(ui + 1, nxt);
-        const char* nA = has_next ? (const char*)g.A + (size_t)nxt.pm * tstep + (size_t)S.kofs(nxt) * 2 : cA; const char* nB = has_next ? (const char*)g.Bt + (size_t)nxt.pn * tstep + (size_t)S.kofs(nxt) * 2 : cB;
-        const int nt = S.nt(cur);
+        const char* nA = has_next ? (const char*)g.A + (size_t)nxt.pm * tstep + (size_t)S.kofs(nxt) * 2 + (nxt.hf == 2 ? hstep : 0) : cA; const char* nB = has_next ? (const char*)g.Bt + (size_t)nxt.pn * tstep + (size_t)S.kofs(nxt) * 2 : cB;
+        const int nt = S.nt(cur); const bool whole = cur.hf == 0;
         for (int t = 0; t < nt; t += 2) {
             const bool last = (t == nt - 2);
             const char* a1 = cA + (size_t)(t + 1) * kstep;
@@ -272,12 +280,12 @@
             if constexpr (SP2) {
             PG8_LDB(B0, 0, 0); PG8_LDB(B1, 0, 1); PG8_SCHED; PG8_LDA(At, 0, 0); PG8_STAGE(PG8_SA(1, 1), a1 + hstep);
             PG8_WAIT_V(8); PG8_WAIT_L(0); PG8_BAR; PG8_MMA(0, 0, At, B0); PG8_MMA(0, 1, At, B1); PG8_BAR; PG8_SCHED;
-            PG8_LDA(At, 0, 1); PG8_STAGE(PG8_SB(0, 0), b2); PG8_STAGE(PG8_SB(0, 1), b2 + hstep); PG8_STAGE(PG8_SA(0, 0), a2);
-            PG8_WAIT_V(8); PG8_WAIT_L(0); PG8_BAR; PG8_MMA(1, 0, At, B0); PG8_MMA(1, 1, At, B1); PG8_BAR; PG8_SCHED;
+            if (whole) PG8_LDA(At, 0, 1); PG8_STAGE(PG8_SB(0, 0), b2); PG8_STAGE(PG8_SB(0, 1), b2 + hstep); PG8_STAGE(PG8_SA(0, 0), a2);
+            PG8_WAIT_V(8); PG8_WAIT_L(0); PG8_BAR; if (whole) { PG8_MMA(1, 0, At, B0); PG8_MMA(1, 1, At, B1); } PG8_BAR; PG8_SCHED;
             PG8_LDB(B0, 1, 0); PG8_LDB(B1, 1, 1); PG8_SCHED; PG8_LDA(At, 1, 0); PG8_STAGE(PG8_SA(0, 1), a2 + hstep);
             PG8_WAIT_V(8); PG8_WAIT_L(0); PG8_BAR; PG8_MMA(0, 0, At, B0); PG8_MMA(0, 1, At, B1); PG8_BAR; PG8_SCHED;
-            PG8_LDA(At, 1, 1); PG8_STAGE(PG8_SB(1, 0), b3); PG8_STAGE(PG8_SB(1, 1), b3 + hstep); PG8_STAGE(PG8_SA(1, 0), a3);
-            PG8_WAIT_V(8); PG8_WAIT_L(0); PG8_BAR; PG8_MMA(1, 0, At, B0); PG8_MMA(1, 1, At, B1); PG8_BAR; PG8_SCHED;
+            if (whole) PG8_LDA(At, 1, 1); PG8_STAGE(PG8_SB(1, 0), b3); PG8_STAGE(PG8_SB(1, 1), b3 + hstep); PG8_STAGE(PG8_SA(1, 0), a3);
+            PG8_WAIT_V(8); PG8_WAIT_L(0); PG8_BAR; if (whole) { PG8_MMA(1, 0, At, B0); PG8_MMA(1, 1, At, B1); } PG8_BAR; PG8_SCHED;
             } else {
             PG8_LDB(B0, 0, 0); PG8_SCHED; PG8_LDA(At, 0, 0); PG8_STAGE(PG8_SA(1, 1), a1 + hstep);
             PG8_WAIT_L(8); PG8_BAR; PG8_WAIT_L(0); PG8_MMA(0, 0, At, B0); PG8_BAR; PG8_SCHED;
@@ -328,33 +336,58 @@
         bf16* const hout = this->hout; const float* const ng = this->ng; const float* const nscale0 = this->nscale0; float* const ss = this->ss;
         const int row0 = u.pm * BM + wr * 64 + fr, col0 = u.pn * BM + wc * 32 + 4 * fq; const int b = u.pm >> 3;
         const float* gp = gate0 + (size_t)b * NADA + col0;
-        f32x4 cv[2][2], gs[2][2];
-#pragma unroll
-        for (int bj = 0; bj < 2; ++bj)
-#pragma unroll
-            for (int n = 0; n < 2; ++n) { cv[bj][n] = *(const f32x4*)(gp + bj * HALF + n * 16) * cs;
-                if (NEXT) gs[bj][n] = *(const f32x4*)(ng + col0 + bj * HALF + n * 16) * (1.0f + *(const f32x4*)(nscale0 + (size_t)b * NADA + col0 + bj * HALF + n * 16)); }
-#pragma unroll
-        for (int ai = 0; ai < 2; ++ai)
-#pragma unroll
-            for (int m = 0; m < 4; ++m) { const int row = row0 + ai * HALF + m * 16; const size_t off = (size_t)row * D + col0; float sq = 0.f;
-#pragma unroll
-                for (int bj = 0; bj < 2; ++bj)
-#pragma unroll
-                    for (int n = 0; n < 2; ++n) { const f32x4 xv = *(const f32x4*)(xin + off + bj * HALF + n * 16); const f32x4 xn = xv + cv[bj][n] * acc[ai][bj][m][n];
-                        *(f32x4*)(xout + off + bj * HALF + n * 16) = xn;
-                        if (NEXT) { sq += (xn.x * xn.x + xn.y * xn.y) + (xn.z * xn.z + xn.w * xn.w); const f32x4 hv = xn * gs[bj][n];
-                            u32x2 w; w.x = pk2(hv.x, hv.y); w.y = pk2(hv.z, hv.w); *(u32x2*)(hout + off + bj * HALF + n * 16) = w; } }
-                if (NEXT) { sq += __shfl_xor(sq, 16); sq += __shfl_xor(sq, 32); if (fq == 0) atomicAdd(ss + row, sq); } }
+        { f32x4 cv[2][2];
+#pragma unroll
+          for (int bj = 0; bj < 2; ++bj)
+#pragma unroll
+              for (int n = 0; n < 2; ++n) cv[bj][n] = *(const f32x4*)(gp + bj * HALF + n * 16) * cs;
+#pragma unroll
+          for (int ai = 0; ai < 2; ++ai)
+#pragma unroll
+              for (int bj = 0; bj < 2; ++bj)
+#pragma unroll
+                  for (int m = 0; m < 4; ++m)
+#pragma unroll
+                      for (int n = 0; n < 2; ++n) acc[ai][bj][m][n] *= cv[bj][n]; }
+        f32x4 gs[2][2];
+        if (NEXT) { f32x4 t0[2][2], t1[2][2];
+#pragma unroll
+          for (int bj = 0; bj < 2; ++bj)
+#pragma unroll
+              for (int n = 0; n < 2; ++n) { t0[bj][n] = *(const f32x4*)(ng + col0 + bj * HALF + n * 16); t1[bj][n] = *(const f32x4*)(nscale0 + (size_t)b * NADA + col0 + bj * HALF + n * 16); }
+#pragma unroll
+          for (int bj = 0; bj < 2; ++bj)
+#pragma unroll
+              for (int n = 0; n < 2; ++n) gs[bj][n] = t0[bj][n] * (1.0f + t1[bj][n]); }
+        f32x4 xv[3][2][2];
+#define XU_LOAD(g) do { _Pragma("unroll") for (int bj = 0; bj < 2; ++bj) _Pragma("unroll") for (int n = 0; n < 2; ++n) \
+            xv[(g) % 3][bj][n] = *(const f32x4*)(xin + (size_t)(row0 + ((g) >> 2) * HALF + ((g) & 3) * 16) * D + col0 + bj * HALF + n * 16); } while (0)
+        XU_LOAD(0); XU_LOAD(1);
+#pragma unroll
+        for (int g = 0; g < 8; ++g) {
+            if (g + 2 < 8) XU_LOAD(g + 2);
+            asm volatile("" ::: "memory");
+            const int ai = g >> 2, m = g & 3; const int row = row0 + ai * HALF + m * 16; const size_t off = (size_t)row * D + col0; float sq = 0.f;
+#pragma unroll
+            for (int bj = 0; bj < 2; ++bj)
+#pragma unroll
+                for (int n = 0; n < 2; ++n) { const f32x4 xn = xv[g % 3][bj][n] + acc[ai][bj][m][n];
+                    *(f32x4*)(xout + off + bj * HALF + n * 16) = xn;
+                    if (NEXT) { sq += (xn.x * xn.x + xn.y * xn.y) + (xn.z * xn.z + xn.w * xn.w); const f32x4 hv = xn * gs[bj][n];
+                        u32x2 w; w.x = pk2(hv.x, hv.y); w.y = pk2(hv.z, hv.w); *(u32x2*)(hout + off + bj * HALF + n * 16) = w; } }
+            if (NEXT) { sq += __shfl_xor(sq, 16); sq += __shfl_xor(sq, 32); if (fq == 0) atomicAdd(ss + row, sq); }
+            asm volatile("" ::: "memory");
+        }
+#undef XU_LOAD
         return false;
     }
 };
 struct EpiSwiglu {
     bf16* act; const float* ss; const float* sw0;
     __device__ __forceinline__ bool operator()(f32x4 (&acc)[2][2][4][2], const Unit& u, int wr, int wc, int fr, int fq) const {
-        const int row0 = u.pm * BM + wr * 64 + fr, col0 = u.pn * HALF + wc * 32 + 8 * fq;
+        const int row0 = u.pm * BM + (u.hf == 2 ? HALF : 0) + wr * 64 + fr, col0 = u.pn * HALF + wc * 32 + 8 * fq;
         const float* sp = sw0 + (size_t)(u.pm >> 3) * DIN + u.pn * BM + wc * 32 + 4 * fq;
-        f32x4 sv[2][2];
+        f32x4 sv[2][2]; float sq[2][4];
 #pragma unroll
         for (int bj = 0; bj < 2; ++bj)
 #pragma unroll
@@ -362,35 +395,47 @@
 #pragma unroll
         for (int ai = 0; ai < 2; ++ai)
 #pragma unroll
+            for (int m = 0; m < 4; ++m) sq[ai][m] = ss[row0 + ((ai == 1 && u.hf != 0) ? 0 : ai) * HALF + m * 16];
+        asm volatile("" ::: "memory");
+#pragma unroll
+        for (int ai = 0; ai < 2; ++ai) { if (ai == 1 && u.hf != 0) break;
+#pragma unroll
             for (int m = 0; m < 4; ++m) {
-                const int row = row0 + ai * HALF + m * 16; const float rs = __builtin_amdgcn_rsqf(ss[row] * (1.0f / D) + RMS_EPS);
+                const int row = row0 + ai * HALF + m * 16; const float rs = __builtin_amdgcn_rsqf(sq[ai][m] * (1.0f / D) + RMS_EPS);
                 const f32x4 g0 = acc[ai][0][m][0] * rs + sv[0][0], g1 = acc[ai][0][m][1] * rs + sv[0][1], u0 = acc[ai][1][m][0] * rs + sv[1][0], u1 = acc[ai][1][m][1] * rs + sv[1][1];
                 u32x4 w;
                 w.x = pk2(silu_f(g0[0]) * u0[0], silu_f(g0[1]) * u0[1]); w.y = pk2(silu_f(g0[2]) * u0[2], silu_f(g0[3]) * u0[3]);
                 w.z = pk2(silu_f(g1[0]) * u1[0], silu_f(g1[1]) * u1[1]); w.w = pk2(silu_f(g1[2]) * u1[2], silu_f(g1[3]) * u1[3]);
                 *(u32x4*)(act + (size_t)row * DFF + col0) = w;
-            }
+            } }
         return false;
     }
 };
 struct EpiQkvg {
     bf16* out; const float* ss; const float* sw0;
     __device__ __forceinline__ bool operator()(f32x4 (&acc)[2][2][4][2], const Unit& u, int wr, int wc, int fr, int fq) const {
-        const int row0 = u.pm * BM + wr * 64 + fr;
+        const int row0 = u.pm * BM + (u.hf == 2 ? HALF : 0) + wr * 64 + fr; const int nai = u.hf != 0 ? 1 : 2;
         const float* sp = sw0 + (size_t)(u.pm >> 3) * DIN + u.pn * BM + wc * 32 + 4 * fq;
-        float rs[2][4];
+        float rs[2][4]; f32x4 sv[2][2];
+#pragma unroll
+        for (int bj = 0; bj < 2; ++bj) { sv[bj][0] = *(const f32x4*)(sp + bj * HALF); sv[bj][1] = *(const f32x4*)(sp + bj * HALF + 16); }
 #pragma unroll
         for (int ai = 0; ai < 2; ++ai)
 #pragma unroll
-            for (int m = 0; m < 4; ++m) rs[ai][m] = __builtin_amdgcn_rsqf(ss[row0 + ai * HALF + m * 16] * (1.0f / D) + RMS_EPS);
+            for (int m = 0; m < 4; ++m) rs[ai][m] = ss[row0 + (ai < nai ? ai : 0) * HALF + m * 16];
+        asm volatile("" ::: "memory");
+#pragma unroll
+        for (int ai = 0; ai < 2; ++ai)
+#pragma unroll
+            for (int m = 0; m < 4; ++m) rs[ai][m] = __builtin_amdgcn_rsqf(rs[ai][m] * (1.0f / D) + RMS_EPS);
 #pragma unroll
         for (int bj = 0; bj < 2; ++bj) {
             const int c = u.pn * BM + bj * HALF;
             const bool isq = (c < C_KSB) || (c >= C_QDIL && c < C_KDIL) || (c >= C_QSWA && c < C_KSWA), isg = c >= C_GATE;
             const int col0 = c + wc * 32 + 8 * fq;
-            const f32x4 s0 = *(const f32x4*)(sp + bj * HALF), s1 = *(const f32x4*)(sp + bj * HALF + 16);
-#pragma unroll
-            for (int ai = 0; ai < 2; ++ai)
+            const f32x4 s0 = sv[bj][0], s1 = sv[bj][1];
+#pragma unroll
+            for (int ai = 0; ai < 2; ++ai) { if (ai >= nai) break;
 #pragma unroll
                 for (int m = 0; m < 4; ++m) {
                     f32x4 v0 = acc[ai][bj][m][0] * rs[ai][m] + s0, v1 = acc[ai][bj][m][1] * rs[ai][m] + s1;
@@ -400,7 +445,7 @@
                         for (int e = 0; e < 4; ++e) { v0[e] = sigm_f(v0[e]); v1[e] = sigm_f(v1[e]); } }
                     u32x4 w; w.x = pk2(v0[0], v0[1]); w.y = pk2(v0[2], v0[3]); w.z = pk2(v1[0], v1[1]); w.w = pk2(v1[2], v1[3]);
                     *(u32x4*)(out + (size_t)(row0 + ai * HALF + m * 16) * DIN + col0) = w;
-                }
+                } }
         }
         return false;
     }
@@ -411,17 +456,23 @@
     __device__ __forceinline__ bool operator()(f32x4 (&acc)[2][2][4][2], const Unit& u, int wr, int wc, int fr, int fq) const {
         const int row0 = u.pm * BM + wr * 64 + fr; const int br = u.br;
 #pragma unroll
-        for (int ai = 0; ai < 2; ++ai)
+        for (int ai = 0; ai < 2; ++ai) {
+            u32x4 sc[4][2], sn[4][2];
+#pragma unroll
+            for (int m = 0; m < 4; ++m)
+#pragma unroll
+                for (int bj = 0; bj < 2; ++bj) { const size_t go = (size_t)(row0 + ai * HALF + m * 16) * DIN + u.pn * BM + bj * HALF + wc * 32 + 8 * fq;
+                    sc[m][bj] = *(const u32x4*)(gates + go + br * D); if (br < 2) sn[m][bj] = *(const u32x4*)(gates + go + (br + 1) * D); else sn[m][bj] = sc[m][bj]; }
+            asm volatile("" ::: "memory");
 #pragma unroll
             for (int m = 0; m < 4; ++m)
 #pragma unroll
                 for (int bj = 0; bj < 2; ++bj) {
                     const int row = row0 + ai * HALF + m * 16, col0 = u.pn * BM + bj * HALF + wc * 32 + 8 * fq;
-                    const u32x4 sc = *(const u32x4*)(gates + (size_t)row * DIN + br * D + col0);
-                    float f[8] = {bf2f(sc.x & 0xffffu), bf2f(sc.x >> 16), bf2f(sc.y & 0xffffu), bf2f(sc.y >> 16), bf2f(sc.z & 0xffffu), bf2f(sc.z >> 16), bf2f(sc.w & 0xffffu), bf2f(sc.w >> 16)};
+                    const u32x4 c4 = sc[m][bj], n4 = sn[m][bj];
+                    float f[8] = {bf2f(c4.x & 0xffffu), bf2f(c4.x >> 16), bf2f(c4.y & 0xffffu), bf2f(c4.y >> 16), bf2f(c4.z & 0xffffu), bf2f(c4.z >> 16), bf2f(c4.w & 0xffffu), bf2f(c4.w >> 16)};
                     if (br < 2) {
-                        const u32x4 sn = *(const u32x4*)(gates + (size_t)row * DIN + (br + 1) * D + col0);
-                        const float d[8] = {bf2f(sn.x & 0xffffu), bf2f(sn.x >> 16), bf2f(sn.y & 0xffffu), bf2f(sn.y >> 16), bf2f(sn.z & 0xffffu), bf2f(sn.z >> 16), bf2f(sn.w & 0xffffu), bf2f(sn.w >> 16)};
+                        const float d[8] = {bf2f(n4.x & 0xffffu), bf2f(n4.x >> 16), bf2f(n4.y & 0xffffu), bf2f(n4.y >> 16), bf2f(n4.z & 0xffffu), bf2f(n4.z >> 16), bf2f(n4.w & 0xffffu), bf2f(n4.w >> 16)};
 #pragma unroll
                         for (int e = 0; e < 8; ++e) f[e] = f[e] * __builtin_amdgcn_rcpf(fmaxf(d[e], 1e-30f));
                     }
@@ -430,6 +481,8 @@
                     if (br < 2) { acc[ai][bj][m][0] = v0; acc[ai][bj][m][1] = v1; }
                     else { u32x4 w; w.x = pk2(v0[0], v0[1]); w.y = pk2(v0[2], v0[3]); w.z = pk2(v1[0], v1[1]); w.w = pk2(v1[2], v1[3]); *(u32x4*)(out + (size_t)row * D + col0) = w; }
                 }
+            asm volatile("" ::: "memory");
+        }
         return br < 2;
     }
 };
@@ -443,12 +496,12 @@
     pg8::gemm_phase<pg8::EpiXupd<NEXT, HALFCS>, pg8::OrderK, false, true>(F.lds, g, S, E);
 }
 __device__ __forceinline__ void ph_ffn_up(Frame& F, const bf16* A, const bf16* Bt, int l, int j) {
-    pg8::Gemm g{A, Bt, D}; pg8::OrderK S; S.init(M, 2 * DFF, F.G, F.wg); S.ntiles = D / 64;
+    pg8::Gemm g{A, Bt, D}; pg8::OrderK S; S.init(M, 2 * DFF, F.G, F.wg, true); S.ntiles = D / 64;
     pg8::EpiSwiglu E{F.ACT, F.SS + (size_t)(l * 3 + j) * M, F.SW + (size_t)(l * 3 + j) * BATCH * DIN};
     pg8::gemm_phase<pg8::EpiSwiglu, pg8::OrderK, true, true>(F.lds, g, S, E);
 }
 __device__ __forceinline__ void ph_inproj(Frame& F, int l) {
-    pg8::Gemm g{F.H, (const bf16*)(F.ws + WS_W + WO_IN), D}; pg8::OrderK S; S.init(M, DIN, F.G, F.wg); S.ntiles = D / 64;
+    pg8::Gemm g{F.H, (const bf16*)(F.ws + WS_W + WO_IN), D}; pg8::OrderK S; S.init(M, DIN, F.G, F.wg, true); S.ntiles = D / 64;
     pg8::EpiQkvg E{F.QKVG, F.SS + (size_t)(l * 3 + 1) * M, F.SW + (size_t)(l * 3 + 1) * BATCH * DIN};
     pg8::gemm_phase<pg8::EpiQkvg, pg8::OrderK, true, true>(F.lds, g, S, E);
 }
@@ -491,16 +544,19 @@
 __device__ __forceinline__ void pv_tile(const LAS unsigned char* wl, const float (&w)[16], f32x16& o0, f32x16& o1, int lane) {
     const int hh = lane >> 5;
     const LAS unsigned char* vp = wl + LW_V + ((lane >> 4) & 1) * 32 + (lane & 3) * 8 + (4 * hh + ((lane & 15) >> 2)) * 64;
+    s16x4 lo[2][2], hi[2][2];
+#pragma unroll
+    for (int s2 = 0; s2 < 2; ++s2)
+#pragma unroll
+        for (int dh = 0; dh < 2; ++dh) { lo[s2][dh] = vtr(vp + dh * 2048 + s2 * 1024); hi[s2][dh] = vtr(vp + dh * 2048 + s2 * 1024 + 512); }
 #pragma unroll
     for (int s2 = 0; s2 < 2; ++s2) {
         u32x4 pw; pw.x = pk2(w[8 * s2 + 0], w[8 * s2 + 1]); pw.y = pk2(w[8 * s2 + 2], w[8 * s2 + 3]); pw.z = pk2(w[8 * s2 + 4], w[8 * s2 + 5]); pw.w = pk2(w[8 * s2 + 6], w[8 * s2 + 7]);
         const bf16x8 pa = __builtin_bit_cast(bf16x8, pw);
-#pragma unroll
-        for (int dh = 0; dh < 2; ++dh) {
-            const s16x4 lo = vtr(vp + dh * 2048 + s2 * 1024), hi = vtr(vp + dh * 2048 + s2 * 1024 + 512);
-            const bf16x8 vf = {lo[0], lo[1], lo[2], lo[3], hi[0], hi[1], hi[2], hi[3]};
-            if (dh == 0) o0 = __builtin_amdgcn_mfma_f32_32x32x16_bf16(pa, vf, o0, 0, 0, 0); else o1 = __builtin_amdgcn_mfma_f32_32x32x16_bf16(pa, vf, o1, 0, 0, 0);
-        }
+        const bf16x8 v0 = {lo[s2][0][0], lo[s2][0][1], lo[s2][0][2], lo[s2][0][3], hi[s2][0][0], hi[s2][0][1], hi[s2][0][2], hi[s2][0][3]};
+        const bf16x8 v1 = {lo[s2][1][0], lo[s2][1][1], lo[s2][1][2], lo[s2][1][3], hi[s2][1][0], hi[s2][1][1], hi[s2][1][2], hi[s2][1][3]};
+        o0 = __builtin_amdgcn_mfma_f32_32x32x16_bf16(pa, v0, o0, 0, 0, 0);
+        o1 = __builtin_amdgcn_mfma_f32_32x32x16_bf16(pa, v1, o1, 0, 0, 0);
     }
 }
 __device__ __forceinline__ void store_o(LAS unsigned char* wl, const f32x16& o0, const f32x16& o1, float qscale, bf16* dst, const int (&qtok)[4], int lane) {
@@ -525,11 +581,11 @@
 #pragma unroll
     for (int d0 = 0; d0 < 4; ++d0) qf[d0] = *(const bf16x8*)(base + (size_t)(qt * 32 + r) * DIN + C_QSB + h * HD + 16 * d0 + 8 * hh);
     f32x16 o0 = {}, o1 = {}; float carry = 1.0f;
-    for (int kt = qt; kt >= 0; --kt) {
-        int tok[4];
-#pragma unroll
-        for (int i = 0; i < 4; ++i) tok[i] = kt * 32 + (lane >> 3) + 8 * i;
-        KVRegs R; kv_issue(R, base, C_KSB + h * HD, C_VSB + h * HD, tok, lane); kv_write(wl, R, lane);
+    KVRegs R0, R1;
+#define SB_ISSUE(R_, kt_) do { int tok[4]; _Pragma("unroll") for (int i = 0; i < 4; ++i) tok[i] = (kt_) * 32 + (lane >> 3) + 8 * i; kv_issue(R_, base, C_KSB + h * HD, C_VSB + h * HD, tok, lane); } while (0)
+    SB_ISSUE(R0, qt); if (qt > 0) SB_ISSUE(R1, qt - 1);
+    asm volatile("" :: "v"(qf[0]), "v"(qf[1]), "v"(qf[2]), "v"(qf[3]));
+    auto tile = [&](int kt) -> bool {
         const f32x16 S = qk_tile(wl, qf, lane);
         float f[16], be[16];
 #pragma unroll
@@ -548,8 +604,16 @@
 #pragma unroll
         for (int g = 0; g < 16; ++g) { const float eg = hh ? E[g >> 2] : E[g >> 2] * T1[g >> 2]; w[g] = be[g] * (eg * X[g]); }
         pv_tile(wl, w, o0, o1, lane);
-        if (__all(carry < 1.2e-38f)) break;
-    }
+        return __all(carry < 1.2e-38f) != 0;
+    };
+    for (int kt = qt; kt >= 0; kt -= 2) {
+        kv_write(wl, R0, lane); if (kt > 1) SB_ISSUE(R0, kt - 2);
+        if (tile(kt)) break;
+        if (kt == 0) break;
+        kv_write(wl, R1, lane); if (kt > 2) SB_ISSUE(R1, kt - 3);
+        if (tile(kt - 1)) break;
+    }
+#undef SB_ISSUE
     int qtok[4];
 #pragma unroll
     for (int i = 0; i < 4; ++i) qtok[i] = qt * 32 + (lane >> 3) + 8 * i;
@@ -564,18 +628,25 @@
     bf16x8 qf[4];
 #pragma unroll
     for (int d0 = 0; d0 < 4; ++d0) qf[d0] = *(const bf16x8*)(base + (size_t)qtok * DIN + qcol + 16 * d0 + 8 * hh);
-    for (int c = 0; c < NT; ++c) {
+    const int c0 = P0 >= 128 ? 0 : ((128 - P0) >> 5);
+    KVRegs R0, R1;
+#define BAND_ISSUE(R_, cc) do { int tok[4]; const int ib_ = P0 - 128 + 32 * (cc); _Pragma("unroll") for (int i = 0; i < 4; ++i) { const int ix = ib_ + (lane >> 3) + 8 * i; const int tk = kres + d * (ix < 0 ? 0 : ix); tok[i] = tk > SEQ - 1 ? SEQ - 1 : tk; } \
+        kv_issue(R_, base, kcol, vcol, tok, lane); } while (0)
+    BAND_ISSUE(R0, c0); if (c0 + 1 < NT) BAND_ISSUE(R1, c0 + 1);
+    asm volatile("" :: "v"(qf[0]), "v"(qf[1]), "v"(qf[2]), "v"(qf[3]));
+    auto tile = [&](int c) {
         const int idx0 = P0 - 128 + 32 * c;
-        if (idx0 + 31 < 0) continue;
-        int tok[4];
-#pragma unroll
-        for (int i = 0; i < 4; ++i) { const int ix = idx0 + (lane >> 3) + 8 * i; const int tk = kres + d * (ix < 0 ? 0 : ix); tok[i] = tk > SEQ - 1 ? SEQ - 1 : tk; }
-        KVRegs R; kv_issue(R, base, kcol, vcol, tok, lane); kv_write(wl, R, lane);
         const f32x16 S = qk_tile(wl, qf, lane);
-        float sc[16]; bool valid[16]; float mx = -1e30f;
-#pragma unroll
-        for (int g = 0; g < 16; ++g) { const int k = crow(g, hh), rel = sstep * r + 128 - 32 * c - k; valid[g] = (rel >= 0) && (rel <= maxd) && (idx0 + k >= 0);
-            const int ri = rel < 0 ? 0 : (rel > 128 ? 128 : rel); sc[g] = S[g] + bt[ri]; mx = fmaxf(mx, valid[g] ? sc[g] : -1e30f); }
+        float sc[16]; float mx = -1e30f;
+        const int rel0 = sstep * r + 128 - 32 * c - 4 * hh;
+#pragma unroll
+        for (int g = 0; g < 16; ++g) { const int rel = rel0 - (g & 3) - 8 * (g >> 2); const int ri = (rel < -1 ? -1 : (rel > maxd + 1 ? maxd + 1 : rel)) + 1; sc[g] = S[g] + bt[ri]; }
+        if (idx0 < 0) {
+#pragma unroll
+            for (int g = 0; g < 16; ++g) sc[g] = (idx0 + crow(g, hh) >= 0) ? sc[g] : -1e30f;
+        }
+#pragma unroll
+        for (int g = 0; g < 16; ++g) mx = fmaxf(mx, sc[g]);
         mx = fmaxf(mx, swap_other(mx, hh));
         if (__any(mx > st.m + 8.0f)) {
             const float mn = fmaxf(st.m, mx), fsc = __builtin_amdgcn_exp2f(st.m - mn); st.l *= fsc; st.m = mn;
@@ -588,10 +659,18 @@
         }
         float w[16]; float ls = 0.f;
 #pragma unroll
-        for (int g = 0; g < 16; ++g) { w[g] = valid[g] ? __builtin_amdgcn_exp2f(sc[g] - st.m) : 0.0f; ls += w[g]; }
+        for (int g = 0; g < 16; ++g) { w[g] = __builtin_amdgcn_exp2f(sc[g] - st.m); ls += w[g]; }
         st.l += ls;
         pv_tile(wl, w, st.o0, st.o1, lane);
-    }
+    };
+    for (int c = c0; c < NT; c += 2) {
+        kv_write(wl, R0, lane); if (c + 2 < NT) BAND_ISSUE(R0, c + 2);
+        tile(c);
+        if (c + 1 >= NT) break;
+        kv_write(wl, R1, lane); if (c + 3 < NT) BAND_ISSUE(R1, c + 3);
+        tile(c + 1);
+    }
+#undef BAND_ISSUE
 }
 }
 
@@ -599,17 +678,18 @@
     using namespace att;
     LAS float* btab = (LAS float*)(F.lds + LDS_BTAB);
     const float* relb = F.in[I_RELB];
-    for (int idx = F.tid; idx < 12 * 129; idx += NTHREADS) { const int head = idx / 129, rel = idx % 129; const int dd = head < 2 ? 1 : (head < 4 ? 4 : (head < 6 ? 16 : 1));
-        btab[head * BT_PITCH + rel] = relb[t5_bucket(rel * dd) * 12 + head] * LOG2E; }
+    for (int idx = F.tid; idx < 12 * 131; idx += NTHREADS) { const int head = idx / 131, e = idx % 131; const int dd = head < 2 ? 1 : (head < 4 ? 4 : (head < 6 ? 16 : 1)), maxd = head < 6 ? 128 : 127;
+        const int rel = e - 1;
+        btab[head * BT_PITCH + e] = (rel < 0 || rel > maxd) ? -1e30f : relb[t5_bucket(rel * dd) * 12 + head] * LOG2E; }
     __syncthreads();
     LAS unsigned char* wl = F.lds + F.wave * LW_BYTES;
     const int lane = F.lane, r = lane & 31, hh = lane >> 5;
-    const int gw = F.wg * (NTHREADS / 64) + F.wave, NGW = F.G * (NTHREADS / 64);
-    for (int it = gw; it < 1024 + 2048 + 3072; it += NGW) {
-        if (it < 1024) {
+    const int half = F.wave >> 1, NH = F.G * (NTHREADS / 128); const int j0 = F.wg * (NTHREADS / 128) + half;
+    if ((F.wave & 1) == 0) {
+        for (int it = j0; it < 1024; it += NH) {
             const int b = it >> 7, slot = (it >> 6) & 1, r16 = (it >> 2) & 15, i0 = (it & 3) * 32;
             const bf16* base = F.QKVG + (size_t)b * SEQ * DIN; const int qtok = r16 + 16 * (i0 + r);
-            BandState st; st.m = -1e30f; st.l = 0.f; st.o0 = f32x16{}; st.o1 = f32x16{};
+            BandState st; st.m = -1e20f; st.l = 0.f; st.o0 = f32x16{}; st.o1 = f32x16{};
             band_group(st, base, qtok, C_QDIL + (4 + slot) * HD, C_KDIL + (4 + slot) * HD, C_VDIL + (4 + slot) * HD, 16, 1, i0, r16, 5, 128, btab + (4 + slot) * BT_PITCH, wl, lane);
             band_group(st, base, qtok, C_QDIL + (2 + slot) * HD, C_KDIL + (2 + slot) * HD, C_VDIL + (2 + slot) * HD, 4, 4, (r16 >> 2) + 4 * i0, r16 & 3, 8, 128, btab + (2 + slot) * BT_PITCH, wl, lane);
             band_group(st, base, qtok, C_QDIL + slot * HD, C_KDIL + slot * HD, C_VDIL + slot * HD, 1, 16, r16 + 16 * i0, 0, 20, 128, btab + slot * BT_PITCH, wl, lane);
@@ -618,11 +698,14 @@
 #pragma unroll
             for (int i = 0; i < 4; ++i) qt4[i] = r16 + 16 * (i0 + (lane >> 3) + 8 * i);
             store_o(wl, st.o0, st.o1, 1.0f / lt, F.OCAT + (size_t)b * SEQ * OC + 256 + slot * HD, qt4, lane);
-        } else if (it < 3072) {
-            const int x = it - 1024, qt = 63 - (x >> 5), b = (x & 31) >> 2, h = x & 3;
+        }
+    } else {
+        for (int x = j0; x < 2048; x += NH) {
+            const int qt = 63 - (x >> 5), b = (x & 31) >> 2, h = x & 3;
             sb_item(F.QKVG, F.OCAT, b, h, qt, wl, lane);
-        } else {
-            const int x = it - 3072, hq = x % 6, qt = (x / 6) % 64, b = x / 384, kv = hq / 3;
+        }
+        for (int x = j0; x < 3072; x += NH) {
+            const int hq = x % 6, qt = (x / 6) % 64, b = x / 384, kv = hq / 3;
             const bf16* base = F.QKVG + (size_t)b * SEQ * DIN;
             const float sk = F.in[I_SINKS][l * 6 + hq] * LOG2E;
             BandState st; st.m = sk; st.l = 0.f; st.o0 = f32x16{}; st.o1 = f32x16{};
```

Result: faster. 1.945 ms (-7.9%).
